# Kernel tuning notes

Measured on AMD Instinct MI355X. Metric: run time of the kernel, lower is better.

## Reference

```python
"""Two-layer hybrid decoder trunk with post-LayerNorm DeepNorm residuals.

Each layer has two sub-layers.

1. Token mixer. Two parallel causal softmax-attention branches read the same normalised stream
   through one combined input projection:
   - forgetting-attention heads (FoX): per-head data-dependent cumulative forget bias, no other
     positional signal;
   - differential-attention heads: two softmax maps per head whose difference weights the values,
     with a learned lambda, per-head RMS sub-norm and the shared T5 relative-position bias.
   Each branch is projected to D_MODEL, the branches are merged by per-channel sigmoid gates
   computed from the input, and one output projection follows.
2. Channel mixer: a dense SwiGLU on even layers and a top-2-of-8 expert SwiGLU on odd layers.

Residual update for each sub-layer: x <- LayerNorm(alpha * x + sublayer(x)).

Input  x: (BATCH, SEQ, D_MODEL) float32
Output  : (BATCH, SEQ, D_MODEL)
"""
import math
import jax, jax.numpy as jnp
from jax import lax
import numpy as np

D_MODEL = 1024
BATCH = 1
SEQ = 16384
DEPTH = 2

HEAD_DIM = 64
FOX_HEADS = 8
FOX_WIDTH = FOX_HEADS * HEAD_DIM
DIFF_HEADS = 4
DIFF_QK_WIDTH = DIFF_HEADS * 2 * HEAD_DIM
DIFF_V_DIM = 2 * HEAD_DIM
DIFF_V_WIDTH = DIFF_HEADS * DIFF_V_DIM
IN_SPLIT_SIZES = (FOX_WIDTH, FOX_WIDTH, FOX_WIDTH, FOX_HEADS, DIFF_QK_WIDTH, DIFF_QK_WIDTH, DIFF_V_WIDTH, D_MODEL, D_MODEL)
IN_SPLIT_POINTS = tuple(int(p) for p in np.cumsum(IN_SPLIT_SIZES)[:-1])
N_IN = int(sum(IN_SPLIT_SIZES))
FOX_V_OFFSET = 2 * FOX_WIDTH
DIFF_V_OFFSET = 3 * FOX_WIDTH + FOX_HEADS + 2 * DIFF_QK_WIDTH
BLOCK_Q = 128
REL_BUCKETS = 32
REL_MAX_DISTANCE = 128
FGATE_BIAS_INIT = 3.0
D_FF = 2816
N_EXPERTS = 8
TOP_K = 2
D_FF_EXPERT = 3584
LN_EPS = 1e-5
SUBLN_EPS = 1e-5
DEEPNORM_ALPHA = (2.0 * DEPTH) ** 0.25
DEEPNORM_BETA = (8.0 * DEPTH) ** -0.25
N_DENSE = (DEPTH + 1) // 2
N_MOE = DEPTH // 2


def layer_norm(x, g, b):
    x32 = x.astype(jnp.float32)
    mu = jnp.mean(x32, axis=-1, keepdims=True)
    xc = x32 - mu
    var = jnp.mean(xc * xc, axis=-1, keepdims=True)
    y = xc * lax.rsqrt(var + LN_EPS) * g.astype(jnp.float32) + b.astype(jnp.float32)
    return y.astype(x.dtype)


def t5_causal_bucket(dist):
    n = jnp.maximum(dist, 0)
    max_exact = REL_BUCKETS // 2
    nf = jnp.maximum(n, 1).astype(jnp.float32)
    log_part = jnp.log(nf / max_exact) / math.log(REL_MAX_DISTANCE / max_exact) * (REL_BUCKETS - max_exact)
    large = jnp.minimum(max_exact + log_part.astype(jnp.int32), REL_BUCKETS - 1)
    return jnp.where(n < max_exact, n, large)


def fox_attention(q, k, v, log_f):
    B, S, H, Dh = q.shape
    nb = S // BLOCK_Q
    scale = Dh ** -0.5
    cum = jnp.cumsum(log_f.astype(jnp.float32), axis=1)
    cum_k = jnp.transpose(cum, (0, 2, 1))
    kpos = jnp.arange(S)
    qb = jnp.moveaxis(q.reshape(B, nb, BLOCK_Q, H, Dh), 1, 0)
    cb = jnp.moveaxis(cum_k.reshape(B, H, nb, BLOCK_Q), 2, 0)

    def block(args):
        i, qi, ci = args
        qpos = i * BLOCK_Q + jnp.arange(BLOCK_Q)
        s = jnp.einsum('bqhd,bkhd->bhqk', qi, k, preferred_element_type=jnp.float32) * scale
        s = s + ci[..., :, None] - cum_k[:, :, None, :]
        s = jnp.where(kpos[None, :] <= qpos[:, None], s, -jnp.inf)
        p = jax.nn.softmax(s, axis=-1)
        return jnp.einsum('bhqk,bkhd->bqhd', p.astype(v.dtype), v, preferred_element_type=jnp.float32)

    out = lax.map(block, (jnp.arange(nb), qb, cb))
    return jnp.moveaxis(out, 0, 1).reshape(B, S, H, Dh)


def diff_attention(q, k, v, lam, rel_bias):
    B, S, H, _, Dh = q.shape
    nb = S // BLOCK_Q
    scale = Dh ** -0.5
    kpos = jnp.arange(S)
    table = rel_bias.astype(jnp.float32)
    qb = jnp.moveaxis(q.reshape(B, nb, BLOCK_Q, H, 2, Dh), 1, 0)

    def block(args):
        i, qi = args
        qpos = i * BLOCK_Q + jnp.arange(BLOCK_Q)
        dist = qpos[:, None] - kpos[None, :]
        bias = jnp.moveaxis(table[t5_causal_bucket(dist)], -1, 0)
        s = jnp.einsum('bqhcd,bkhcd->bhcqk', qi, k, preferred_element_type=jnp.float32) * scale
        s = s + bias[None, :, None]
        s = jnp.where(dist >= 0, s, -jnp.inf)
        p = jax.nn.softmax(s, axis=-1)
        a = p[:, :, 0] - lam * p[:, :, 1]
        return jnp.einsum('bhqk,bkhe->bqhe', a.astype(v.dtype), v, preferred_element_type=jnp.float32)

    out = lax.map(block, (jnp.arange(nb), qb))
    return jnp.moveaxis(out, 0, 1).reshape(B, S, H, v.shape[-1])


def token_mixer(u, w_in, b_f, lq1, lk1, lq2, lk2, subln_g, w_br_fox, w_br_diff, w_out, rel_bias, lam_init):
    B, S, _ = u.shape
    f32 = jnp.float32
    proj = jnp.einsum('bsd,dn->bsn', u, w_in)
    fq, fk, fv, fg, dq, dk, dv, ga, gb = jnp.split(proj, IN_SPLIT_POINTS, axis=-1)
    log_f = jax.nn.log_sigmoid(fg.astype(f32) + b_f.astype(f32))
    y_fox = fox_attention(fq.reshape(B, S, FOX_HEADS, HEAD_DIM), fk.reshape(B, S, FOX_HEADS, HEAD_DIM),
                          fv.reshape(B, S, FOX_HEADS, HEAD_DIM), log_f)
    y_fox = y_fox.reshape(B, S, FOX_WIDTH).astype(u.dtype)
    lam = (jnp.exp(jnp.sum(lq1.astype(f32) * lk1.astype(f32)))
           - jnp.exp(jnp.sum(lq2.astype(f32) * lk2.astype(f32))) + lam_init)
    o = diff_attention(dq.reshape(B, S, DIFF_HEADS, 2, HEAD_DIM), dk.reshape(B, S, DIFF_HEADS, 2, HEAD_DIM),
                       dv.reshape(B, S, DIFF_HEADS, DIFF_V_DIM), lam, rel_bias)
    o = o * lax.rsqrt(jnp.mean(o * o, axis=-1, keepdims=True) + SUBLN_EPS) * subln_g.astype(f32) * (1.0 - lam_init)
    y_diff = o.reshape(B, S, DIFF_V_WIDTH).astype(u.dtype)
    branch_fox = y_fox @ w_br_fox
    branch_diff = y_diff @ w_br_diff
    merged = jax.nn.sigmoid(ga) * branch_fox + jax.nn.sigmoid(gb) * branch_diff
    return merged @ w_out


def swiglu(x, w_gate_up, w_down):
    g, up = jnp.split(x @ w_gate_up, 2, axis=-1)
    return (jax.nn.silu(g) * up) @ w_down


def moe_swiglu(x, w_router, w_gate_up, w_down):
    logits = (x @ w_router).astype(jnp.float32)
    top_v, top_i = lax.top_k(logits, TOP_K)
    gates = jax.nn.softmax(top_v, axis=-1)
    combine = jnp.sum(jax.nn.one_hot(top_i, N_EXPERTS, dtype=jnp.float32) * gates[..., None], axis=-2)
    y = jnp.zeros_like(x)
    for e in range(N_EXPERTS):
        y = y + combine[..., e:e + 1].astype(x.dtype) * swiglu(x, w_gate_up[e], w_down[e])
    return y


def setup_inputs(seed: int = 0) -> dict:
    key = jax.random.key(seed)
    ks = jax.random.split(key, 32)
    f32 = jnp.float32

    def nrm(k, shape, scale):
        return jax.random.normal(k, shape, f32) * scale

    col_scale = np.ones((N_IN,), np.float32)
    col_scale[FOX_V_OFFSET:FOX_V_OFFSET + FOX_WIDTH] = DEEPNORM_BETA
    col_scale[DIFF_V_OFFSET:DIFF_V_OFFSET + DIFF_V_WIDTH] = DEEPNORM_BETA
    w_in = nrm(ks[3], (DEPTH, D_MODEL, N_IN), D_MODEL ** -0.5) * jnp.asarray(col_scale)
    return {
        'x': nrm(ks[0], (BATCH, SEQ, D_MODEL), 1.0),
        'ln_in_g': 1.0 + nrm(ks[1], (D_MODEL,), 0.02),
        'ln_in_b': nrm(ks[2], (D_MODEL,), 0.02),
        'w_in': w_in,
        'b_fgate': FGATE_BIAS_INIT + nrm(ks[4], (DEPTH, FOX_HEADS), 0.5),
        'lam_q1': nrm(ks[5], (DEPTH, HEAD_DIM), 0.1),
        'lam_k1': nrm(ks[6], (DEPTH, HEAD_DIM), 0.1),
        'lam_q2': nrm(ks[7], (DEPTH, HEAD_DIM), 0.1),
        'lam_k2': nrm(ks[8], (DEPTH, HEAD_DIM), 0.1),
        'subln_g': 1.0 + nrm(ks[9], (DEPTH, DIFF_V_DIM), 0.02),
        'w_branch_fox': nrm(ks[10], (DEPTH, FOX_WIDTH, D_MODEL), FOX_WIDTH ** -0.5 * DEEPNORM_BETA),
        'w_branch_diff': nrm(ks[11], (DEPTH, DIFF_V_WIDTH, D_MODEL), DIFF_V_WIDTH ** -0.5 * DEEPNORM_BETA),
        'w_out': nrm(ks[12], (DEPTH, D_MODEL, D_MODEL), D_MODEL ** -0.5 * DEEPNORM_BETA),
        'ln_mix_g': 1.0 + nrm(ks[13], (DEPTH, D_MODEL), 0.02),
        'ln_mix_b': nrm(ks[14], (DEPTH, D_MODEL), 0.02),
        'rel_bias': nrm(ks[15], (REL_BUCKETS, DIFF_HEADS), 0.5),
        'w_ffn_gate_up': nrm(ks[16], (N_DENSE, D_MODEL, 2 * D_FF), D_MODEL ** -0.5 * DEEPNORM_BETA),
        'w_ffn_down': nrm(ks[17], (N_DENSE, D_FF, D_MODEL), D_FF ** -0.5 * DEEPNORM_BETA),
        'w_router': nrm(ks[18], (N_MOE, D_MODEL, N_EXPERTS), D_MODEL ** -0.5),
        'w_expert_gate_up': nrm(ks[19], (N_MOE, N_EXPERTS, D_MODEL, 2 * D_FF_EXPERT), D_MODEL ** -0.5 * DEEPNORM_BETA),
        'w_expert_down': nrm(ks[20], (N_MOE, N_EXPERTS, D_FF_EXPERT, D_MODEL), D_FF_EXPERT ** -0.5 * DEEPNORM_BETA),
        'ln_ffn_g': 1.0 + nrm(ks[21], (DEPTH, D_MODEL), 0.02),
        'ln_ffn_b': nrm(ks[22], (DEPTH, D_MODEL), 0.02),
    }


def reference(x, ln_in_g, ln_in_b, w_in, b_fgate, lam_q1, lam_k1, lam_q2, lam_k2, subln_g,
              w_branch_fox, w_branch_diff, w_out, ln_mix_g, ln_mix_b, rel_bias,
              w_ffn_gate_up, w_ffn_down, w_router, w_expert_gate_up, w_expert_down,
              ln_ffn_g, ln_ffn_b):
    h = layer_norm(x, ln_in_g, ln_in_b)
    for l in range(DEPTH):
        lam_init = 0.8 - 0.6 * math.exp(-0.3 * l)
        mix = token_mixer(h, w_in[l], b_fgate[l], lam_q1[l], lam_k1[l], lam_q2[l], lam_k2[l], subln_g[l],
                          w_branch_fox[l], w_branch_diff[l], w_out[l], rel_bias, lam_init)
        h = layer_norm(DEEPNORM_ALPHA * h + mix, ln_mix_g[l], ln_mix_b[l])
        if l % 2 == 0:
            f = swiglu(h, w_ffn_gate_up[l // 2], w_ffn_down[l // 2])
        else:
            f = moe_swiglu(h, w_router[l // 2], w_expert_gate_up[l // 2], w_expert_down[l // 2])
        h = layer_norm(DEEPNORM_ALPHA * h + f, ln_ffn_g[l], ln_ffn_b[l])
    return h
```

## Files before the change

### kernel.hip

```cpp
#include <hip/hip_runtime.h>
#include <hip/hip_cooperative_groups.h>
#include <hip/hip_bf16.h>
#include <cstdio>
#include <cstdint>
#include <cmath>
namespace cg = cooperative_groups;
namespace pg8 {
#define PG8_LAS __attribute__((address_space(3)))
typedef unsigned short bf16_t;
typedef short bf16x8 __attribute__((ext_vector_type(8)));
typedef float f32x4 __attribute__((ext_vector_type(4)));
typedef unsigned u32x4 __attribute__((ext_vector_type(4)));
constexpr int BM = 256, BK = 64, HALF = 128, HTB = HALF * BK * 2  , STAGE_BYTES = 8 * HTB, NXCD = 8, WGM = 8;

__host__ __device__ __forceinline__ int lds_byte(int r, int c) { const int st = (r >> 4) * 2 + (c >> 5), rr = r & 15, cc = c & 31, ob = rr * 64 + cc * 2; return st * 1024 + (ob ^ (((ob >> 9) & 1) << 5)); }
__host__ __device__ __forceinline__ void stage_rc(int b, int& R, int& C) { const int st = b / 1024, sb = b % 1024, swz = sb ^ (((sb >> 9) & 1) << 5); R = (st >> 1) * 16 + swz / 64; C = (st & 1) * 32 + (swz % 64) / 2; }
__host__ __device__ __forceinline__ int perm32(int rho) { const int n = rho >> 4, i = rho & 15; return 8 * (i >> 2) + 4 * n + (i & 3); }

struct Unit { int pm, pn; int koff = 0; int aux = 0; };
struct Gemm { const bf16_t* A; const bf16_t* Bt; int M, N, K; int ld = 0; };

struct StaticOrder {
    int nM, nN, nwg, G, c;
    __host__ __device__ void init(int M, int N, int G_, int c_) { nM = M / BM; nN = N / BM; nwg = nM * nN; G = G_; c = c_; }
    __host__ __device__ bool next(int i, Unit& u) const {
        const long L = (long)i * G + c; if (L >= nwg) return false;
        int wgid = (int)L; { const int q = nwg / NXCD, r = nwg % NXCD, xcd = wgid % NXCD, off = wgid / NXCD; wgid = (xcd < r ? xcd * (q + 1) : r * (q + 1) + (xcd - r) * q) + off; }
        const int nig = WGM * nN, gid = wgid / nig, fm = gid * WGM, gsz = (nM - fm) < WGM ? (nM - fm) : WGM;
        u.pm = fm + ((wgid % nig) % gsz); u.pn = (wgid % nig) / gsz; return true;
    }
    __device__ __forceinline__ void a_ready(const Unit&) const {}
    __device__ __forceinline__ void done(const Unit&) const {}
};

__device__ __forceinline__ unsigned cvt_pk_bf16(float lo, float hi) { unsigned r; asm volatile("v_cvt_pk_bf16_f32 %0, %1, %2" : "=v"(r) : "v"(lo), "v"(hi)); return r; }
__device__ __forceinline__ float sigm(float x) { return __builtin_amdgcn_rcpf(1.f + __builtin_amdgcn_exp2f(-1.4426950408889634f * x)); }
__device__ __forceinline__ float bf_lo(unsigned w) { return __uint_as_float(w << 16); }
__device__ __forceinline__ float bf_hi(unsigned w) { return __uint_as_float(w & 0xffff0000u); }
constexpr int NPROJ = 5120, M_ROWS = 16384;
struct EpiProj {
    static constexpr bool PERM = true, AFTER_DRAIN = false;
    bf16_t* O; float qscale; unsigned* nrm;
    __device__ __forceinline__ void operator()(const f32x4 (&acc)[2][2][4][2], const Unit& u, int wr, int wc, int fr, int fq) const {
        const int pn = u.pn; const float sc = (pn < 2 || (pn >= 6 && pn < 8)) ? qscale : 1.f; const bool gate = pn >= 12;
        const int row0 = u.pm * BM + wr * 64 + fr;
        const int seg = pn >> 1;
#pragma unroll
        for (int ai = 0; ai < 2; ++ai)
#pragma unroll
            for (int m = 0; m < 4; ++m) { const size_t row = (size_t)(row0 + ai * HALF + m * 16);
#pragma unroll
                for (int bj = 0; bj < 2; ++bj) { f32x4 v0 = acc[ai][bj][m][0], v1 = acc[ai][bj][m][1];
                    if (gate) { v0 = (f32x4){sigm(v0[0]), sigm(v0[1]), sigm(v0[2]), sigm(v0[3])}; v1 = (f32x4){sigm(v1[0]), sigm(v1[1]), sigm(v1[2]), sigm(v1[3])}; }
                    else { v0 = v0 * sc; v1 = v1 * sc; }
                    u32x4 w; w.x = cvt_pk_bf16(v0[0], v0[1]); w.y = cvt_pk_bf16(v0[2], v0[3]); w.z = cvt_pk_bf16(v1[0], v1[1]); w.w = cvt_pk_bf16(v1[2], v1[3]);
                    const int g64 = 4 * (pn & 1) + 2 * bj + (wc >> 1), cin = 32 * (wc & 1) + 8 * fq;
                    bf16_t* dst;
                    if (gate) dst = O + (size_t)6 * 512 * M_ROWS + row * 2048 + (pn - 12) * BM + bj * HALF + wc * 32 + 8 * fq;
                    else if (seg == 5) dst = O + (size_t)5 * 512 * M_ROWS + ((size_t)(g64 >> 1) * M_ROWS + row) * 128 + 64 * (g64 & 1) + cin;
                    else dst = O + (size_t)seg * 512 * M_ROWS + ((size_t)g64 * M_ROWS + row) * 64 + cin;
                    *(u32x4*)dst = w; } }
        if (pn < 4) {
            float mx[2] = {0.f, 0.f};
#pragma unroll
            for (int ai = 0; ai < 2; ++ai)
#pragma unroll
                for (int m = 0; m < 4; ++m)
#pragma unroll
                    for (int bj = 0; bj < 2; ++bj) { const f32x4 v0 = acc[ai][bj][m][0] * sc, v1 = acc[ai][bj][m][1] * sc;
                        float ss = (v0[0] * v0[0] + v0[1] * v0[1]) + (v0[2] * v0[2] + v0[3] * v0[3]) + (v1[0] * v1[0] + v1[1] * v1[1]) + (v1[2] * v1[2] + v1[3] * v1[3]);
                        ss += __shfl_xor(ss, 16); ss += __shfl_xor(ss, 32); mx[bj] = fmaxf(mx[bj], ss); }
#pragma unroll
            for (int bj = 0; bj < 2; ++bj) { float v = mx[bj]; v = fmaxf(v, __shfl_xor(v, 1)); v = fmaxf(v, __shfl_xor(v, 2)); v = fmaxf(v, __shfl_xor(v, 4)); v = fmaxf(v, __shfl_xor(v, 8));
                if (fr == 0 && fq == 0) atomicMax(nrm + (pn >> 1) * 16 + (4 * (pn & 1) + 2 * bj + (wc >> 1)) * 2 + (wc & 1), __float_as_uint(v)); }
        }
    }
};
struct EpiMerge {
    static constexpr bool PERM = true, AFTER_DRAIN = false;
    const bf16_t* proj; float* T; bf16_t* merged;
    __device__ __forceinline__ void operator()(const f32x4 (&acc)[2][2][4][2], const Unit& u, int wr, int wc, int fr, int fq) const {
        const bool second = u.pn >= 4; const int pn = second ? u.pn - 4 : u.pn, pm = second ? u.pm - 64 : u.pm;
        const int row0 = pm * BM + wr * 64 + fr, col0 = pn * BM + wc * 32 + 8 * fq; const int goff = second ? 1024 : 0;
#pragma unroll
        for (int ai = 0; ai < 2; ++ai)
#pragma unroll
            for (int m = 0; m < 4; ++m) { const size_t row = (size_t)(row0 + ai * HALF + m * 16);
#pragma unroll
                for (int bj = 0; bj < 2; ++bj) { const int col = col0 + bj * HALF;
                    const u32x4 gw = *(const u32x4*)(proj + (size_t)6 * 512 * M_ROWS + row * 2048 + goff + col);
                    const f32x4 g0 = (f32x4){bf_lo(gw.x), bf_hi(gw.x), bf_lo(gw.y), bf_hi(gw.y)}, g1 = (f32x4){bf_lo(gw.z), bf_hi(gw.z), bf_lo(gw.w), bf_hi(gw.w)};
                    f32x4 v0 = acc[ai][bj][m][0] * g0, v1 = acc[ai][bj][m][1] * g1; bf16_t* mp = merged + row * 1024 + col;
                    if (second) { const u32x4 tw = *(const u32x4*)mp;
                        v0 = v0 + (f32x4){bf_lo(tw.x), bf_hi(tw.x), bf_lo(tw.y), bf_hi(tw.y)}; v1 = v1 + (f32x4){bf_lo(tw.z), bf_hi(tw.z), bf_lo(tw.w), bf_hi(tw.w)}; }
                    u32x4 w; w.x = cvt_pk_bf16(v0[0], v0[1]); w.y = cvt_pk_bf16(v0[2], v0[3]); w.z = cvt_pk_bf16(v1[0], v1[1]); w.w = cvt_pk_bf16(v1[2], v1[3]);
                    *(u32x4*)mp = w; }
                asm volatile("" ::: "memory"); }
    }
};
struct PrevLN { const float* src; const float* stats; const float* g; const float* b; };
struct EpiResid {
    static constexpr bool PERM = false, AFTER_DRAIN = false;
    PrevLN p; float* z; float alpha;
    __device__ __forceinline__ void operator()(const f32x4 (&acc)[2][2][4][2], const Unit& u, int wr, int wc, int fr, int fq) const {
        int row0 = u.pm * BM + wr * 64 + fr, col0 = u.pn * BM + wc * 32 + 4 * fq; asm volatile("" : "+v"(row0), "+v"(col0));
        typedef float f32x2v __attribute__((ext_vector_type(2)));
#pragma unroll
        for (int ai = 0; ai < 2; ++ai)
#pragma unroll
            for (int m = 0; m < 4; ++m) { const int row = row0 + ai * HALF + m * 16; const size_t ro = (size_t)row * 1024 + col0; const f32x2v st = *(const f32x2v*)(p.stats + 2 * row);
#pragma unroll
                for (int bj = 0; bj < 2; ++bj)
#pragma unroll
                    for (int n = 0; n < 2; ++n) { const int c = col0 + bj * HALF + n * 16; const size_t off = ro + bj * HALF + n * 16;
                        const f32x4 sv = *(const f32x4*)(p.src + off), gv = *(const f32x4*)(p.g + c), bv = *(const f32x4*)(p.b + c);
                        const f32x4 hv = (sv - st.x) * st.y * gv + bv; *(f32x4*)(z + off) = hv * alpha + acc[ai][bj][m][n]; }
                asm volatile("" ::: "memory"); }
    }
};
struct EpiSwiglu {
    static constexpr bool PERM = true, AFTER_DRAIN = false;
    bf16_t* O; int ldo; int nper;
    __device__ __forceinline__ void operator()(const f32x4 (&acc)[2][2][4][2], const Unit& u, int wr, int wc, int fr, int fq) const {
        const int pnl = u.pn % nper; const int row0 = u.pm * BM + wr * 64 + fr, col0 = pnl * HALF + wc * 32 + 8 * fq;
#pragma unroll
        for (int ai = 0; ai < 2; ++ai)
#pragma unroll
            for (int m = 0; m < 4; ++m) { const f32x4 g0 = acc[ai][0][m][0], g1 = acc[ai][0][m][1], u0 = acc[ai][1][m][0], u1 = acc[ai][1][m][1]; float r[8];
#pragma unroll
                for (int i = 0; i < 4; ++i) { r[i] = g0[i] * sigm(g0[i]) * u0[i]; r[4 + i] = g1[i] * sigm(g1[i]) * u1[i]; }
                u32x4 w; w.x = cvt_pk_bf16(r[0], r[1]); w.y = cvt_pk_bf16(r[2], r[3]); w.z = cvt_pk_bf16(r[4], r[5]); w.w = cvt_pk_bf16(r[6], r[7]);
                *(u32x4*)(O + (size_t)(row0 + ai * HALF + m * 16) * ldo + col0) = w; }
    }
};
struct EpiStoreF32 {
    static constexpr bool PERM = false, AFTER_DRAIN = false;
    float* O; int nper;
    __device__ __forceinline__ void operator()(const f32x4 (&acc)[2][2][4][2], const Unit& u, int wr, int wc, int fr, int fq) const {
        const int pnl = u.pn % nper; const int row0 = u.pm * BM + wr * 64 + fr, col0 = pnl * BM + wc * 32 + 4 * fq;
#pragma unroll
        for (int ai = 0; ai < 2; ++ai)
#pragma unroll
            for (int m = 0; m < 4; ++m) { const size_t ro = (size_t)(row0 + ai * HALF + m * 16) * 1024 + col0;
#pragma unroll
                for (int bj = 0; bj < 2; ++bj)
#pragma unroll
                    for (int n = 0; n < 2; ++n) *(f32x4*)(O + ro + bj * HALF + n * 16) = acc[ai][bj][m][n]; }
    }
};
__device__ __forceinline__ void map_unit(int L, int nM, int nN, Unit& u) {
    const int nwg = nM * nN; int wgid = L; { const int q = nwg / NXCD, r = nwg % NXCD, xcd = wgid % NXCD, off = wgid / NXCD; wgid = (xcd < r ? xcd * (q + 1) : r * (q + 1) + (xcd - r) * q) + off; }
    const int nig = WGM * nN, gid = wgid / nig, fm = gid * WGM, gsz = (nM - fm) < WGM ? (nM - fm) : WGM;
    u.pm = fm + ((wgid % nig) % gsz); u.pn = (wgid % nig) / gsz;
}
__device__ __forceinline__ int main_units(int nwg, int G) { const int full = (nwg / G) * G, r = nwg - full; return (r > 0 && r <= G / 8 && full > 0) ? full : nwg; }
constexpr int TAIL_KS = 7, TAIL_K = 512;
typedef int i32x4 __attribute__((ext_vector_type(4)));
struct TableOrder {
    const i32x4* t; int n, G, c;
    __device__ bool next(int i, Unit& u) const { const int j = i * G + c; if (j >= n) return false; const i32x4 e = t[j]; u.pm = e.x; u.pn = e.y; u.koff = e.z; u.aux = e.w; return true; }
    __device__ __forceinline__ void a_ready(const Unit&) const {}
    __device__ __forceinline__ void done(const Unit&) const {}
};
struct EpiStoreTail {
    static constexpr bool PERM = false, AFTER_DRAIN = false;
    float* part;
    __device__ __forceinline__ void operator()(const f32x4 (&acc)[2][2][4][2], const Unit& u, int wr, int wc, int fr, int fq) const {
        float* base = part + (size_t)u.aux * 65536;
        int row0 = wr * 64 + fr, col0 = wc * 32 + 4 * fq; asm volatile("" : "+v"(row0), "+v"(col0));
#pragma unroll
        for (int ai = 0; ai < 2; ++ai)
#pragma unroll
            for (int m = 0; m < 4; ++m) { const size_t ro = (size_t)(row0 + ai * HALF + m * 16) * 256 + col0;
#pragma unroll
                for (int bj = 0; bj < 2; ++bj)
#pragma unroll
                    for (int n = 0; n < 2; ++n) *(f32x4*)(base + ro + bj * HALF + n * 16) = acc[ai][bj][m][n]; }
    }
};
struct MergeOrder {
    StaticOrder b;
    __device__ bool next(int i, Unit& u) const { if (!b.next(i >> 1, u)) return false; if (i & 1) { u.pm += 64; u.pn += 4; } return true; }
    __device__ __forceinline__ void a_ready(const Unit&) const {}
    __device__ __forceinline__ void done(const Unit&) const {}
};
struct MoeOrder {
    StaticOrder b; const int* te; int nper;
    __device__ bool next(int i, Unit& u) const { if (!b.next(i, u)) return false; u.pn += te[u.pm] * nper; return true; }
    __device__ __forceinline__ void a_ready(const Unit&) const {}
    __device__ __forceinline__ void done(const Unit&) const {}
};

template <class Epi, class Sched, bool ALIGN_EPI = false, bool SP2 = false>
__device__ __forceinline__ void gemm_phase(PG8_LAS unsigned char* lds, const Gemm g, const Sched& S, const Epi& E) {
    int tid = threadIdx.x; asm volatile("" : "+v"(tid)); const int wid = __builtin_amdgcn_readfirstlane(tid >> 6), lane = tid & 63, wr = wid >> 2, wc = wid & 3, fr = lane & 15, fq = lane >> 4;
    const int K = g.K, nt = K / BK, LD = g.ld ? g.ld : g.K;
    unsigned voffA[2], voffB[2];
#pragma unroll
    for (int i = 0; i < 2; ++i) { int R, C; stage_rc(tid * 16 + i * 8192, R, C); const int Rb = Epi::PERM ? ((R & ~31) + perm32(R & 31)) : R;
        voffA[i] = (unsigned)(R * LD + C) * 2u; voffB[i] = (unsigned)(Rb * LD + C) * 2u; }
    const unsigned kstep = (unsigned)(BK * 2);
    const unsigned hstep = (unsigned)HALF * LD * 2;
    const unsigned tstep = 2 * hstep;
    const unsigned ldsw = (unsigned)wid * 1024u;
    const int aoff = lds_byte(wr * 64 + fr, fq * 8), boff = lds_byte(wc * 32 + fr, fq * 8);
#define PG8_SA(b, h) (((b) * 2 + (h)) * HTB)
#define PG8_SB(b, h) ((4 + (b) * 2 + (h)) * HTB)
    const __amdgpu_buffer_rsrc_t rs_voffA = __builtin_amdgcn_make_buffer_rsrc((void*)g.A, 0, 0x7fffffff, 0x00020000);
    const __amdgpu_buffer_rsrc_t rs_voffB = __builtin_amdgcn_make_buffer_rsrc((void*)g.Bt, 0, 0x7fffffff, 0x00020000);
#define PG8_STAGE(bufoff, gbase, voff) do { _Pragma("unroll") for (int _i = 0; _i < 2; ++_i) \
        __builtin_amdgcn_raw_ptr_buffer_load_lds(rs_##voff, (PG8_LAS unsigned*)(lds + (bufoff) + ldsw + _i * 8192), 16, (int)(voff)[_i], (int)(gbase), 0, 0); } while (0)
#define PG8_LDA(dst, b, h) do { _Pragma("unroll") for (int m = 0; m < 4; ++m) _Pragma("unroll") for (int k = 0; k < 2; ++k) dst[m][k] = *(const PG8_LAS bf16x8*)(lds + PG8_SA(b, h) + aoff + m * 2048 + k * 1024); } while (0)
#define PG8_LDB(dst, b, h) do { _Pragma("unroll") for (int n = 0; n < 2; ++n) _Pragma("unroll") for (int k = 0; k < 2; ++k) dst[n][k] = *(const PG8_LAS bf16x8*)(lds + PG8_SB(b, h) + boff + n * 2048 + k * 1024); } while (0)
#define PG8_MMA(ai, bj, At, Bt) do { __builtin_amdgcn_s_setprio(1); _Pragma("unroll") for (int m = 0; m < 4; ++m) _Pragma("unroll") for (int n = 0; n < 2; ++n) _Pragma("unroll") for (int k = 0; k < 2; ++k) \
        acc[ai][bj][m][n] = __builtin_amdgcn_mfma_f32_16x16x32_bf16(Bt[n][k], At[m][k], acc[ai][bj][m][n], 0, 0, 0); __builtin_amdgcn_s_setprio(0); } while (0)
#define PG8_WAIT_V(n) asm volatile("s_waitcnt vmcnt(" #n ")" ::: "memory")
#define PG8_WAIT_L(n) asm volatile("s_waitcnt lgkmcnt(" #n ")" ::: "memory")
#define PG8_BAR __builtin_amdgcn_s_barrier()
#define PG8_SCHED __builtin_amdgcn_sched_barrier(0)
    Unit cur, nxt; int ui = 0;
    if (!S.next(0, cur)) return;
    f32x4 acc[2][2][4][2];
#pragma unroll
    for (int a = 0; a < 2; ++a)
#pragma unroll
        for (int b = 0; b < 2; ++b)
#pragma unroll
            for (int m = 0; m < 4; ++m)
#pragma unroll
                for (int n = 0; n < 2; ++n) acc[a][b][m][n] = (f32x4){0.f, 0.f, 0.f, 0.f};
    bf16x8 At[4][2], B0[2][2], B1[2][2];
    unsigned cA = (unsigned)cur.pm * tstep + (unsigned)cur.koff * 2u, cB = (unsigned)cur.pn * tstep + (unsigned)cur.koff * 2u;
    S.a_ready(cur);
    if constexpr (SP2) {
        PG8_STAGE(PG8_SB(0, 0), cB, voffB); PG8_STAGE(PG8_SB(0, 1), cB + hstep, voffB); PG8_STAGE(PG8_SA(0, 0), cA, voffA); PG8_STAGE(PG8_SA(0, 1), cA + hstep, voffA);
        if (wr == 1) PG8_BAR;
        PG8_WAIT_V(2); PG8_BAR;
        PG8_STAGE(PG8_SB(1, 0), cB + kstep, voffB); PG8_STAGE(PG8_SA(1, 0), cA + kstep, voffA); PG8_STAGE(PG8_SB(1, 1), cB + hstep + kstep, voffB);
        PG8_WAIT_V(6); PG8_BAR;
    } else {
        PG8_STAGE(PG8_SB(0, 0), cB, voffB); PG8_STAGE(PG8_SA(0, 0), cA, voffA); PG8_STAGE(PG8_SB(0, 1), cB + hstep, voffB); PG8_STAGE(PG8_SA(0, 1), cA + hstep, voffA);
        if (wr == 1) PG8_BAR;
        PG8_WAIT_V(4); PG8_BAR;
        PG8_STAGE(PG8_SB(1, 0), cB + kstep, voffB); PG8_STAGE(PG8_SA(1, 0), cA + kstep, voffA); PG8_STAGE(PG8_SB(1, 1), cB + hstep + kstep, voffB);
        PG8_WAIT_V(6); PG8_BAR;
    }
    for (;;) {
        const bool has_next = S.next(ui + 1, nxt);
        const unsigned nA = has_next ? (unsigned)nxt.pm * tstep + (unsigned)nxt.koff * 2u : cA, nB = has_next ? (unsigned)nxt.pn * tstep + (unsigned)nxt.koff * 2u : cB;
        for (int t = 0; t < nt; t += 2) {
            const bool last = (t == nt - 2);
            const unsigned a1 = cA + (unsigned)(t + 1) * kstep;
            const unsigned a2 = last ? nA : cA + (unsigned)(t + 2) * kstep, b2 = last ? nB : cB + (unsigned)(t + 2) * kstep;
            const unsigned a3 = a2 + kstep, b3 = b2 + kstep;
            if (last && has_next) S.a_ready(nxt);
            if constexpr (SP2) {
            PG8_LDB(B0, 0, 0); PG8_LDB(B1, 0, 1); PG8_SCHED; PG8_LDA(At, 0, 0); PG8_STAGE(PG8_SA(1, 1), a1 + hstep, voffA);
            PG8_WAIT_V(8); PG8_WAIT_L(0); PG8_BAR; PG8_MMA(0, 0, At, B0); PG8_MMA(0, 1, At, B1); PG8_BAR; PG8_SCHED;
            PG8_LDA(At, 0, 1); PG8_STAGE(PG8_SB(0, 0), b2, voffB); PG8_STAGE(PG8_SB(0, 1), b2 + hstep, voffB); PG8_STAGE(PG8_SA(0, 0), a2, voffA);
            PG8_WAIT_V(8); PG8_WAIT_L(0); PG8_BAR; PG8_MMA(1, 0, At, B0); PG8_MMA(1, 1, At, B1); PG8_BAR; PG8_SCHED;
            PG8_LDB(B0, 1, 0); PG8_LDB(B1, 1, 1); PG8_SCHED; PG8_LDA(At, 1, 0); PG8_STAGE(PG8_SA(0, 1), a2 + hstep, voffA);
            PG8_WAIT_V(8); PG8_WAIT_L(0); PG8_BAR; PG8_MMA(0, 0, At, B0); PG8_MMA(0, 1, At, B1); PG8_BAR; PG8_SCHED;
            PG8_LDA(At, 1, 1); PG8_STAGE(PG8_SB(1, 0), b3, voffB); PG8_STAGE(PG8_SB(1, 1), b3 + hstep, voffB); PG8_STAGE(PG8_SA(1, 0), a3, voffA);
            PG8_WAIT_V(8); PG8_WAIT_L(0); PG8_BAR; PG8_MMA(1, 0, At, B0); PG8_MMA(1, 1, At, B1); PG8_BAR; PG8_SCHED;
            } else {
            PG8_LDB(B0, 0, 0); PG8_SCHED; PG8_LDA(At, 0, 0); PG8_STAGE(PG8_SA(1, 1), a1 + hstep, voffA);
            PG8_WAIT_L(8); PG8_BAR; PG8_WAIT_L(0); PG8_MMA(0, 0, At, B0); PG8_BAR; PG8_SCHED;
            PG8_LDB(B1, 0, 1); PG8_STAGE(PG8_SB(0, 0), b2, voffB);
            PG8_BAR; PG8_WAIT_L(0); PG8_MMA(0, 1, At, B1); PG8_BAR;
            PG8_LDA(At, 0, 1); PG8_STAGE(PG8_SA(0, 0), a2, voffA);
            PG8_BAR; PG8_WAIT_L(0); PG8_MMA(1, 0, At, B0); PG8_BAR; PG8_SCHED;
            PG8_STAGE(PG8_SB(0, 1), b2 + hstep, voffB);
            PG8_WAIT_V(6); PG8_BAR; PG8_MMA(1, 1, At, B1); PG8_BAR;
            PG8_LDB(B0, 1, 0); PG8_SCHED; PG8_LDA(At, 1, 0); PG8_STAGE(PG8_SA(0, 1), a2 + hstep, voffA);
            PG8_WAIT_L(8); PG8_BAR; PG8_WAIT_L(0); PG8_MMA(0, 0, At, B0); PG8_BAR; PG8_SCHED;
            PG8_LDB(B1, 1, 1); PG8_STAGE(PG8_SB(1, 0), b3, voffB);
            PG8_BAR; PG8_WAIT_L(0); PG8_MMA(0, 1, At, B1); PG8_BAR;
            PG8_LDA(At, 1, 1); PG8_STAGE(PG8_SA(1, 0), a3, voffA);
            PG8_BAR; PG8_WAIT_L(0); PG8_MMA(1, 0, At, B0); PG8_BAR; PG8_SCHED;
            PG8_STAGE(PG8_SB(1, 1), b3 + hstep, voffB);
            PG8_WAIT_V(6); PG8_BAR; PG8_MMA(1, 1, At, B1); PG8_BAR;
            }
        }
        if constexpr (ALIGN_EPI) { if (wr == 0) PG8_BAR; }
        if constexpr (!Epi::AFTER_DRAIN) { E(acc, cur, wr, wc, fr, fq); S.done(cur); }
        if (!has_next) break;
#pragma unroll
        for (int a = 0; a < 2; ++a)
#pragma unroll
            for (int b = 0; b < 2; ++b)
#pragma unroll
                for (int m = 0; m < 4; ++m)
#pragma unroll
                    for (int n = 0; n < 2; ++n) acc[a][b][m][n] = (f32x4){0.f, 0.f, 0.f, 0.f};
        cur = nxt; cA = nA; cB = nB; ++ui;
        if constexpr (ALIGN_EPI) { if (wr == 1) PG8_BAR; }
    }
    PG8_WAIT_V(0);
    if constexpr (!ALIGN_EPI) { if (wr == 0) PG8_BAR; }
    PG8_BAR;
    if constexpr (Epi::AFTER_DRAIN) { E.fused(acc, cur, wr, wc, fr, fq, lds, wid, lane); S.done(cur); }
#undef PG8_SA
#undef PG8_SB
#undef PG8_STAGE
#undef PG8_LDA
#undef PG8_LDB
#undef PG8_MMA
#undef PG8_WAIT_V
#undef PG8_WAIT_L
#undef PG8_BAR
#undef PG8_SCHED
}
}
namespace attn_body {
#ifdef NOBIAS
constexpr bool NOBIAS_=true;
#else
constexpr bool NOBIAS_=false;
#endif
using bf16=__hip_bfloat16;
using bf16x8=__attribute__((ext_vector_type(8)))short;
using s16x4=__attribute__((ext_vector_type(4)))short;
using f32x16=__attribute__((ext_vector_type(16)))float;
using u32x4=__attribute__((ext_vector_type(4)))unsigned;
constexpr int SEQ=16384,D=64,PITCH=64,OPITCH=512;
constexpr int NW=8,QBLK=32,QB=QBLK*NW,KVBLK=64,NQB=SEQ/QB;
__device__ __forceinline__ int crow(int r,int hi){return (r&3)+8*(r>>2)+4*hi;}
#define SBAR() __builtin_amdgcn_sched_barrier(0)
__device__ __forceinline__ void cmask(f32x16&p0,f32x16&p1,int jb,int qrel,int hi){
  const float NEG=-INFINITY; int kb=64*jb+4*hi;
  #pragma unroll
  for(int r=0;r<16;++r){int kv=kb+(r&3)+8*(r>>2); if(kv>qrel)p0[r]=NEG; if(kv+32>qrel)p1[r]=NEG;}
}

typedef float f32x4a __attribute__((ext_vector_type(4)));
__device__ __forceinline__ void biasf(f32x16&p0,f32x16&p1,const __attribute__((address_space(3))) float*p){
  #pragma unroll
  for(int j=0;j<4;++j){ const f32x4a a=*(const __attribute__((address_space(3))) f32x4a*)(p+8*j), b=*(const __attribute__((address_space(3))) f32x4a*)(p+32+8*j);
    p0[4*j]+=a[0];p0[4*j+1]+=a[1];p0[4*j+2]+=a[2];p0[4*j+3]+=a[3]; p1[4*j]+=b[0];p1[4*j+1]+=b[1];p1[4*j+2]+=b[2];p1[4*j+3]+=b[3];
    asm volatile("":"+v"(p0),"+v"(p1)); __builtin_amdgcn_sched_barrier(0); }
}
__device__ __forceinline__ void biasd(f32x16&p0,f32x16&p1,const __attribute__((address_space(3))) float*lut,int base){
  #pragma unroll
  for(int r=0;r<16;++r){ const int d0=base-((r&3)+8*(r>>2)); unsigned i0=(unsigned)d0; i0=i0>127u?127u:i0; unsigned i1=(unsigned)(d0-32); i1=i1>127u?127u:i1; p0[r]+=lut[i0]; p1[r]+=lut[i1];
    if((r&3)==3){ asm volatile("":"+v"(p0),"+v"(p1)); __builtin_amdgcn_sched_barrier(0); } }
}
typedef float f32x2a __attribute__((ext_vector_type(2)));
__device__ __forceinline__ void submh(f32x16&p0,f32x16&p1,float mh){ const f32x2a m2={mh,mh};
  #pragma unroll
  for(int r=0;r<16;r+=2){ f32x2a a={p0[r],p0[r+1]}, b={p1[r],p1[r+1]}; a=a-m2; b=b-m2; p0[r]=a[0];p0[r+1]=a[1];p1[r]=b[0];p1[r+1]=b[1]; }
}
constexpr int NSLOT=3, SLOTB=8192;
constexpr int LDS_K=0, LDS_V=NSLOT*SLOTB, LDS_WS=2*NSLOT*SLOTB, LDS_OST=LDS_WS+NW*64*4, LDS_KB=LDS_OST+NW*4096, LDS_CNT=LDS_KB+SEQ*4, LDS_BYTES=LDS_CNT+64;
constexpr float C2=0.125f*1.4426950408889634f;
__device__ __forceinline__ void glds16(const void*gsrc,unsigned lds_dst){unsigned keep;
  asm volatile("s_mov_b32 %0, m0\n\ts_mov_b32 m0, %2\n\ts_nop 0\n\tglobal_load_lds_dwordx4 %1, off\n\ts_mov_b32 m0, %0":"=&s"(keep):"v"(gsrc),"s"(lds_dst):"memory");}
__device__ __forceinline__ float max3f(float a,float b,float c){float r;asm("v_max3_f32 %0, %1, %2, %3":"=v"(r):"v"(a),"v"(b),"v"(c));return r;}
__device__ __forceinline__ float max2f(float a,float b){float r;asm("v_max_f32_e32 %0, %1, %2":"=v"(r):"v"(a),"v"(b));return r;}
__device__ __forceinline__ float fadd_s(float a,float b){float r;asm("v_add_f32_e32 %0, %1, %2":"=v"(r):"v"(a),"v"(b));return r;}
__device__ __forceinline__ float fsub_s(float a,float b){float r;asm("v_sub_f32_e32 %0, %1, %2":"=v"(r):"v"(a),"v"(b));return r;}
typedef float f32x2_t __attribute__((ext_vector_type(2))); typedef __bf16 bf16x2_t __attribute__((ext_vector_type(2)));
__device__ __forceinline__ unsigned cvtpk_s(float lo,float hi){f32x2_t v={lo,hi};bf16x2_t b=__builtin_convertvector(v,bf16x2_t);return __builtin_bit_cast(unsigned,b);}
#define WAIT_BAR(N) asm volatile("s_waitcnt vmcnt(" #N ") lgkmcnt(0)\n\ts_barrier":::"memory")

__device__ __forceinline__ void qkt(f32x16&p0,f32x16&p1,const char*Kslot,const bf16x8*qr,const f32x16&negm,int r32,int hi){
  const char*kb=Kslot+hi*1024+r32*16;
  #pragma unroll
  for(int d0=0;d0<4;++d0){
    const bf16x8 b0=*reinterpret_cast<const bf16x8*>(kb+d0*2048);
    const bf16x8 b1=*reinterpret_cast<const bf16x8*>(kb+d0*2048+512);
    if(d0==0){p0=__builtin_amdgcn_mfma_f32_32x32x16_bf16(b0,qr[0],negm,0,0,0);p1=__builtin_amdgcn_mfma_f32_32x32x16_bf16(b1,qr[0],negm,0,0,0);}
    else{p0=__builtin_amdgcn_mfma_f32_32x32x16_bf16(b0,qr[d0],p0,0,0,0);p1=__builtin_amdgcn_mfma_f32_32x32x16_bf16(b1,qr[d0],p1,0,0,0);}}
}
typedef __attribute__((address_space(3))) const char* lds_cptr;
typedef short v4i16_t __attribute__((ext_vector_type(4)));
__device__ __forceinline__ void kload8(bf16x8*kf,lds_cptr kp){
  kf[0]=*(const __attribute__((address_space(3))) bf16x8*)(kp);      kf[1]=*(const __attribute__((address_space(3))) bf16x8*)(kp+512);
  kf[2]=*(const __attribute__((address_space(3))) bf16x8*)(kp+2048); kf[3]=*(const __attribute__((address_space(3))) bf16x8*)(kp+2560);
  kf[4]=*(const __attribute__((address_space(3))) bf16x8*)(kp+4096); kf[5]=*(const __attribute__((address_space(3))) bf16x8*)(kp+4608);
  kf[6]=*(const __attribute__((address_space(3))) bf16x8*)(kp+6144); kf[7]=*(const __attribute__((address_space(3))) bf16x8*)(kp+6656);
}
__device__ __forceinline__ void kload2(bf16x8*kf,lds_cptr kp,int j){ kf[2*j]=*(const __attribute__((address_space(3))) bf16x8*)(kp+j*2048); kf[2*j+1]=*(const __attribute__((address_space(3))) bf16x8*)(kp+j*2048+512); }
__device__ __forceinline__ s16x4 vtr(lds_cptr p){ return __builtin_bit_cast(s16x4,__builtin_amdgcn_ds_read_tr16_b64_v4i16((__attribute__((address_space(3))) v4i16_t*)p)); }
__device__ __forceinline__ float rowmax(const f32x16&p0,const f32x16&p1){
  float a=max3f(p0[0],p0[1],p1[0]),b=max3f(p0[2],p0[3],p1[1]);a=max3f(a,p1[2],p1[3]);
  #pragma unroll
  for(int r=4;r<16;r+=4){a=max3f(a,p0[r],p0[r+1]);b=max3f(b,p0[r+2],p0[r+3]);a=max3f(a,p1[r],p1[r+1]);b=max3f(b,p1[r+2],p1[r+3]);}
  const float m=max2f(a,b);
  auto rr=__builtin_amdgcn_permlane32_swap(__float_as_uint(m),__float_as_uint(m),false,false);
  return max2f(__uint_as_float(rr[0]),__uint_as_float(rr[1]));
}
__device__ __forceinline__ void pv(f32x16*o,int vb,bf16x8 pa0,bf16x8 pa1,bf16x8 pa2,bf16x8 pa3){
  #pragma unroll
  for(int d0=0;d0<2;++d0){s16x4 lo[4],hi[4];
    #pragma unroll
    for(int ks=0;ks<4;++ks){
      asm volatile("ds_read_b64_tr_b16 %0,%1 offset:%c2":"=&v"(lo[ks]):"v"(vb),"i"(d0*4096+ks*1024):"memory");
      asm volatile("ds_read_b64_tr_b16 %0,%1 offset:%c2":"=&v"(hi[ks]):"v"(vb),"i"(d0*4096+ks*1024+512):"memory");}
    asm volatile("s_waitcnt lgkmcnt(0)":::"memory");SBAR();
    #define PK(k) (bf16x8){lo[k][0],lo[k][1],lo[k][2],lo[k][3],hi[k][0],hi[k][1],hi[k][2],hi[k][3]}
    o[d0]=__builtin_amdgcn_mfma_f32_32x32x16_bf16(pa0,PK(0),o[d0],0,0,0);
    o[d0]=__builtin_amdgcn_mfma_f32_32x32x16_bf16(pa1,PK(1),o[d0],0,0,0);
    o[d0]=__builtin_amdgcn_mfma_f32_32x32x16_bf16(pa2,PK(2),o[d0],0,0,0);
    o[d0]=__builtin_amdgcn_mfma_f32_32x32x16_bf16(pa3,PK(3),o[d0],0,0,0);
    #undef PK
  }
}

#ifndef ATTN_STORE16
#define ATTN_STORE16(p,v) (*(u32x4*)(p)=(v))
#endif
template<int MODE,int THRL> __device__ __forceinline__ void attn_unit(int qb,const bf16*Q,const bf16*__restrict__ K,const bf16*__restrict__ V,bf16*O,const float*__restrict__ cum,const float*__restrict__ relb,const float thr,char*shm){
  int tid=threadIdx.x; asm volatile("":"+v"(tid)); const int lane=tid&63,r32=lane&31,hi=lane>>5; const int wid=__builtin_amdgcn_readfirstlane(tid>>6);
  const int q0=qb*QB;
  const bf16*Qw=Q+(long)(q0+wid*QBLK)*PITCH;
  typedef __attribute__((address_space(3))) float* lds_fptr;
  const lds_fptr kb3=(lds_fptr)(__attribute__((address_space(3))) char*)shm+LDS_KB/4;
  if constexpr(MODE==0){ const float cref=cum[q0]; for(int i=tid;i<q0+QB;i+=NW*64)kb3[i]=(cref-cum[i])*1.4426950408889634f; }
  int tskip=0;
  if constexpr(MODE==0){
    asm volatile("s_waitcnt lgkmcnt(0)\n\ts_barrier":::"memory");
    const int ntf=(q0+QB)/KVBLK; const int c=(tid<ntf)?(kb3[64*tid+63]<=-thr?1:0):0;
    const int cnt=__popcll(__ballot(c));
    const __attribute__((address_space(3))) int* cw=(const __attribute__((address_space(3))) int*)((__attribute__((address_space(3))) char*)shm+LDS_CNT);
    if(lane==0)((__attribute__((address_space(3))) int*)cw)[wid]=cnt;
    asm volatile("s_waitcnt lgkmcnt(0)\n\ts_barrier":::"memory");
    tskip=(cw[0]+cw[1]+cw[2]+cw[3])&~1; tskip=__builtin_amdgcn_readfirstlane(tskip);
  }
  else { if(tid<128){ int bk=tid; if(tid>=16){ bk=16+(int)(__logf((float)tid*(1.f/16.f))/2.0794415416798357f*16.f); bk=bk>31?31:bk; } kb3[tid]=(relb[bk*4]-relb[31*4])*1.4426950408889634f; } }
  const unsigned lds0=(unsigned)(uintptr_t)shm;
  float*wsf=(float*)(shm+LDS_WS)+wid*64;
  const bf16*Kh=K+(long)tskip*KVBLK*PITCH,*Vh=V+(long)tskip*KVBLK*PITCH; const lds_fptr kbt=kb3+64*tskip;
  const bf16*ksrc=Kh+(long)lane*PITCH+wid*8;
  const bf16*vsrc=Vh+(long)(16*(wid&3)+(lane>>2))*PITCH+(wid>>2)*32+(lane&3)*8;
  const unsigned kdst=lds0+LDS_K+wid*1024, vdst=lds0+LDS_V+wid*1024;
  #define DMA_K(t,slot) glds16(ksrc+(long)(t)*KVBLK*PITCH,(unsigned)__builtin_amdgcn_readfirstlane(kdst+(slot)))
  #define DMA_V(t,slot) glds16(vsrc+(long)(t)*KVBLK*PITCH,(unsigned)__builtin_amdgcn_readfirstlane(vdst+(slot)))
  const int vb0=(int)(lds0+LDS_V)+((lane>>4)&1)*32+(lane&3)*8+(4*hi+((lane&15)>>2))*64;
  const char*Kbase=shm+LDS_K; bf16x8 kf[8];
  const lds_cptr shm3=(lds_cptr)shm; const lds_cptr kp0=shm3+LDS_K+hi*1024+r32*16; const lds_cptr vp0=shm3+LDS_V+((lane>>4)&1)*32+(lane&3)*8+(4*hi+((lane&15)>>2))*64;
  const int NT=(q0+QB)/KVBLK-tskip;
  DMA_K(0,0);DMA_V(0,0);DMA_K(1,SLOTB);
  bf16x8 qr[4];
  #pragma unroll
  for(int d0=0;d0<4;++d0)qr[d0]=*reinterpret_cast<const bf16x8*>(&Qw[(long)r32*PITCH+d0*16+hi*8]);
  float mhat=0.f,l_reg=0.f;f32x16 o[2];o[0]=f32x16{};o[1]=f32x16{};const f32x16 z16=f32x16{};
  const int qrel=wid*QBLK+r32;
  #define CMASK(P0,P1,t) do{int jb_=(t)-(NT-4); if(jb_>=0)cmask(P0,P1,jb_,qrel,hi);}while(0)
  #define BIAS(P0,P1,t) do{ if constexpr(NOBIAS_) {} else if constexpr(MODE==0){ biasf(P0,P1,kbt+(64*(t)+4*hi)); } else { biasd(P0,P1,kb3,qrel-64*((t)-(NT-4))-4*hi); } }while(0)
  bool resc=false;
  #define START(P0,P1) do{ const float rm=rowmax(P0,P1); resc=false; \
    { const float dl=rm; mhat=fadd_s(mhat,dl); \
      _Pragma("unroll") for(int r=0;r<16;++r){P0[r]=fsub_s(P0[r],dl);P1[r]=fsub_s(P1[r],dl);} \
      } \
    _Pragma("unroll") for(int r=0;r<16;++r)P0[r]=__builtin_amdgcn_exp2f(P0[r]); }while(0)
  #define RESC() do{ if(resc){ asm volatile("s_waitcnt lgkmcnt(0)":::"memory"); \
      _Pragma("unroll") for(int d_=0;d_<2;++d_) _Pragma("unroll") for(int r=0;r<16;++r)o[d_][r]*=wsf[crow(r,hi)]; } }while(0)
  f32x16 pA0,pA1,pB0,pB1;
  int sl_prev=0,sl_cur=0,sl_next=SLOTB;
  #define ROT() do{sl_prev=sl_cur;sl_cur=sl_next;sl_next=(sl_next==(NSLOT-1)*SLOTB)?0:sl_next+SLOTB;}while(0)
  DMA_K(2,2*SLOTB);
  WAIT_BAR(3);
  qkt(pA0,pA1,Kbase,qr,z16,r32,hi);asm volatile("s_nop 15\n\ts_nop 7":"+v"(pA0),"+v"(pA1));BIAS(pA0,pA1,0);CMASK(pA0,pA1,0);
  START(pA0,pA1);
  _Pragma("unroll") for(int r=0;r<16;++r)pA1[r]=__builtin_amdgcn_exp2f(pA1[r]);
  WAIT_BAR(0);
  DMA_K(3,0);DMA_V(1,SLOTB);
  ROT();
  kload8(kf,kp0+sl_cur);
  WAIT_BAR(2);
  s16x4 vlo[8],vhi[8]; u32x4 pw0,pw1,pw2,pw3;
  #define PKW(P,B) cvtpk_s(P[B],P[B+1])
  #define PAF(k) __builtin_bit_cast(bf16x8,pw##k)
  #define VFR(i) (bf16x8){vlo[i][0],vlo[i][1],vlo[i][2],vlo[i][3],vhi[i][0],vhi[i][1],vhi[i][2],vhi[i][3]}
  #define PIN(x) asm volatile("":"+v"(x))
  #define MX3(a,b,c) __builtin_fmaxf(__builtin_fmaxf((a),(b)),(c))
  #define GAPA(MF,A0,A1,A2,A3,W0,W1,PW) do{ MF; sacc+=A0; sacc+=A1; sacc+=A2; sacc+=A3; PIN(sacc); W0; W1; PIN(PW); SBAR(); }while(0)
  #define EX(v) __builtin_amdgcn_exp2f(v)
  #define GAPB(MF,X,B) do{ MF; X[B]=EX(X[B]); X[B+1]=EX(X[B+1]); X[B+2]=EX(X[B+2]); X[B+3]=EX(X[B+3]); PIN(X); SBAR(); }while(0)
  #define VRD(i) do{ vlo[i]=vtr(vp_+(((i)>>2)*4096+((i)&3)*1024)); vhi[i]=vtr(vp_+(((i)>>2)*4096+((i)&3)*1024+512)); }while(0)
  #define KRD(G,j) do{ if(G){ kload2(kf,kp0+sl_next,j); SBAR(); } }while(0)
  #define STEP(C0,C1,P0,P1,t,GK,GV,GL) do{ SBAR(); \
    const lds_cptr vp_=vp0+sl_prev; \
    VRD(0); SBAR(); float sacc=(P0[0]+P0[1]); \
    GAPA(C0=__builtin_amdgcn_mfma_f32_32x32x16_bf16(kf[0],qr[0],z16,0,0,0), P0[2],P0[3],P0[4],P0[5],     pw0[0]=PKW(P0,0), pw0[1]=PKW(P0,2), pw0); \
    VRD(4); SBAR(); GAPA(C1=__builtin_amdgcn_mfma_f32_32x32x16_bf16(kf[1],qr[0],z16,0,0,0), P0[6],P0[7],P0[8],P0[9],     pw0[2]=PKW(P0,4), pw0[3]=PKW(P0,6), pw0); \
    VRD(1); SBAR(); GAPA(C0=__builtin_amdgcn_mfma_f32_32x32x16_bf16(kf[2],qr[1],C0,0,0,0),   P0[10],P0[11],P0[12],P0[13], pw1[0]=PKW(P0,8), pw1[1]=PKW(P0,10), pw1); \
    VRD(5); SBAR(); GAPA(C1=__builtin_amdgcn_mfma_f32_32x32x16_bf16(kf[3],qr[1],C1,0,0,0),   P0[14],P0[15],P1[0],P1[1],   pw1[2]=PKW(P0,12),pw1[3]=PKW(P0,14), pw1); \
    VRD(2); SBAR(); GAPA(C0=__builtin_amdgcn_mfma_f32_32x32x16_bf16(kf[4],qr[2],C0,0,0,0),   P1[2],P1[3],P1[4],P1[5],     pw2[0]=PKW(P1,0), pw2[1]=PKW(P1,2), pw2); \
    VRD(6); SBAR(); GAPA(C1=__builtin_amdgcn_mfma_f32_32x32x16_bf16(kf[5],qr[2],C1,0,0,0),   P1[6],P1[7],P1[8],P1[9],     pw2[2]=PKW(P1,4), pw2[3]=PKW(P1,6), pw2); \
    VRD(3); SBAR(); GAPA(C0=__builtin_amdgcn_mfma_f32_32x32x16_bf16(kf[6],qr[3],C0,0,0,0),   P1[10],P1[11],P1[12],P1[13], pw3[0]=PKW(P1,8), pw3[1]=PKW(P1,10), pw3); \
    VRD(7); SBAR(); GAPA(C1=__builtin_amdgcn_mfma_f32_32x32x16_bf16(kf[7],qr[3],C1,0,0,0),   P1[14],P1[15],0.f,0.f,       pw3[2]=PKW(P1,12),pw3[3]=PKW(P1,14), pw3); \
    l_reg+=sacc; \
    if(GK){DMA_K((t)+3,sl_cur);} if(GV){DMA_V((t)+1,sl_next);} \
    BIAS(C0,C1,t); CMASK(C0,C1,t); submh(C0,C1,mhat); \
    { float a=MX3(C0[0],C0[1],C1[0]),b=MX3(C0[2],C0[3],C1[1]); a=MX3(a,C1[2],C1[3]); \
      _Pragma("unroll") for(int r=4;r<16;r+=4){a=MX3(a,C0[r],C0[r+1]);b=MX3(b,C0[r+2],C0[r+3]);a=MX3(a,C1[r],C1[r+1]);b=MX3(b,C1[r+2],C1[r+3]);} \
      float rm=__builtin_fmaxf(a,b); { auto rr=__builtin_amdgcn_permlane32_swap(__float_as_uint(rm),__float_as_uint(rm),false,false); rm=__builtin_fmaxf(__uint_as_float(rr[0]),__uint_as_float(rr[1])); } \
      resc=false; \
      if(__builtin_expect(__any(rm>(float)THRL),0)){ const float dl=__builtin_fmaxf(rm,0.f); mhat+=dl; \
        _Pragma("unroll") for(int r=0;r<16;++r){C0[r]-=dl;C1[r]-=dl;} \
        const float f=__builtin_amdgcn_exp2f(-dl); l_reg*=f; if(hi==0)wsf[r32]=f; resc=true; } } \
    SBAR(); \
    GAPB(o[0]=__builtin_amdgcn_mfma_f32_32x32x16_bf16(PAF(0),VFR(0),o[0],0,0,0), C0,0); \
    GAPB(o[1]=__builtin_amdgcn_mfma_f32_32x32x16_bf16(PAF(0),VFR(4),o[1],0,0,0), C0,4); \
    KRD(GL,0); GAPB(o[0]=__builtin_amdgcn_mfma_f32_32x32x16_bf16(PAF(1),VFR(1),o[0],0,0,0), C0,8); \
    KRD(GL,1); GAPB(o[1]=__builtin_amdgcn_mfma_f32_32x32x16_bf16(PAF(1),VFR(5),o[1],0,0,0), C0,12); \
    KRD(GL,2); GAPB(o[0]=__builtin_amdgcn_mfma_f32_32x32x16_bf16(PAF(2),VFR(2),o[0],0,0,0), C1,0); \
    KRD(GL,3); GAPB(o[1]=__builtin_amdgcn_mfma_f32_32x32x16_bf16(PAF(2),VFR(6),o[1],0,0,0), C1,4); \
    GAPB(o[0]=__builtin_amdgcn_mfma_f32_32x32x16_bf16(PAF(3),VFR(3),o[0],0,0,0), C1,8); \
    GAPB(o[1]=__builtin_amdgcn_mfma_f32_32x32x16_bf16(PAF(3),VFR(7),o[1],0,0,0), C1,12); \
    }while(0)
  int t=1;
  #undef CMASK
  #define CMASK(P0,P1,t) do{}while(0)
  #undef BIAS
  #define BIAS(P0,P1,t) do{ if constexpr(NOBIAS_) {} else if constexpr(MODE==0){ biasf(P0,P1,kbt+(64*(t)+4*hi)); } }while(0)
  constexpr int NEAR=(MODE==1)?7:5;
  for(;t+NEAR<NT;t+=2){
    STEP(pB0,pB1,pA0,pA1,t,true,true,true);     WAIT_BAR(2); RESC(); ROT();
    STEP(pA0,pA1,pB0,pB1,t+1,true,true,true);   WAIT_BAR(2); RESC(); ROT();
  }
  #undef CMASK
  #define CMASK(P0,P1,t) do{int jb_=(t)-(NT-4); if(jb_>=0)cmask(P0,P1,jb_,qrel,hi);}while(0)
  #undef BIAS
  #define BIAS(P0,P1,t) do{ if constexpr(NOBIAS_) {} else if constexpr(MODE==0){ biasf(P0,P1,kbt+(64*(t)+4*hi)); } else { biasd(P0,P1,kb3,qrel-64*((t)-(NT-4))-4*hi); } }while(0)
  #define ENDW(tt) do{ if((tt)+3<NT){WAIT_BAR(2);} else if((tt)+2<NT){WAIT_BAR(1);} else {WAIT_BAR(0);} }while(0)
  for(;t+1<NT;t+=2){
    STEP(pB0,pB1,pA0,pA1,t,(t+3<NT),(t+1<NT),(t+1<NT));       ENDW(t);   RESC(); ROT();
    STEP(pA0,pA1,pB0,pB1,t+1,(t+4<NT),(t+2<NT),(t+2<NT));     ENDW(t+1); RESC(); ROT();
  }
  STEP(pB0,pB1,pA0,pA1,NT-1,false,false,false); RESC();
  { float sacc=pB0[0]+pB0[1]; _Pragma("unroll") for(int r=2;r<16;++r)sacc+=pB0[r]; _Pragma("unroll") for(int r=0;r<16;++r)sacc+=pB1[r]; l_reg+=sacc;
    pw0=(u32x4){PKW(pB0,0),PKW(pB0,2),PKW(pB0,4),PKW(pB0,6)};pw1=(u32x4){PKW(pB0,8),PKW(pB0,10),PKW(pB0,12),PKW(pB0,14)};pw2=(u32x4){PKW(pB1,0),PKW(pB1,2),PKW(pB1,4),PKW(pB1,6)};pw3=(u32x4){PKW(pB1,8),PKW(pB1,10),PKW(pB1,12),PKW(pB1,14)};
    SBAR(); pv(o,vb0+sl_cur,PAF(0),PAF(1),PAF(2),PAF(3)); }
  #undef PKW
  #undef PAF
  #undef VFR
  #undef PIN
  #undef MX3
  #undef GAPA
  #undef GAPB
  #undef EX
  #undef VRD
  #undef KRD
  #undef STEP
  #undef ENDW
  {auto rr=__builtin_amdgcn_permlane32_swap(__float_as_uint(l_reg),__float_as_uint(l_reg),false,false);l_reg=__uint_as_float(rr[0])+__uint_as_float(rr[1]);}
  if(hi==0)wsf[32+r32]=l_reg;asm volatile("s_waitcnt lgkmcnt(0)":::"memory");
  float rli[16];
  #pragma unroll
  for(int r=0;r<16;++r)rli[r]=__builtin_amdgcn_rcpf(wsf[32+crow(r,hi)]);
  bf16*Ow=O+(long)(q0+wid*QBLK)*OPITCH;
  { bf16*stg=(bf16*)(shm+LDS_OST)+wid*2048;
    #pragma unroll
    for(int r=0;r<16;++r){const int orow=crow(r,hi);
      #pragma unroll
      for(int d0=0;d0<2;++d0)stg[orow*64+d0*32+r32]=__float2bfloat16(o[d0][r]*rli[r]);}
    asm volatile("s_waitcnt lgkmcnt(0)":::"memory");
    #pragma unroll
    for(int i=0;i<4;++i){const int row=i*8+(lane>>3),ch=lane&7; const u32x4 v=*(const u32x4*)(stg+row*64+ch*8); ATTN_STORE16(Ow+(long)row*OPITCH+ch*8,v);} }
  asm volatile("s_waitcnt lgkmcnt(0)\n\ts_barrier":::"memory");
  #undef DMA_K
  #undef DMA_V
  #undef CMASK
  #undef BIAS
  #undef START
  #undef RESC
  #undef ROT
}
template<int THRL> __device__ __forceinline__ void attn_unit_d(int qb,const bf16*Q,const bf16*__restrict__ K,const bf16*__restrict__ V,bf16*O,const float*__restrict__ cum,const float*__restrict__ relb,const float thr,char*shm){
  int tid=threadIdx.x; asm volatile("":"+v"(tid)); const int lane=tid&63,r32=lane&31,hi=lane>>5; const int wid=__builtin_amdgcn_readfirstlane(tid>>6);
  constexpr int MODE=1; constexpr int VSLOT=16384; constexpr int LDS_WS=LDS_V+NSLOT*VSLOT, LDS_OST=LDS_WS+NW*64*4, LDS_KB=LDS_OST+NW*4096; static_assert(LDS_KB+512<=LDS_BYTES,"lds");
  const int q0=qb*QB;
  const bf16*Qw=Q+(long)(q0+wid*QBLK)*PITCH;
  typedef __attribute__((address_space(3))) float* lds_fptr;
  const lds_fptr kb3=(lds_fptr)(__attribute__((address_space(3))) char*)shm+LDS_KB/4;
  if constexpr(MODE==0){ const float cref=cum[q0]; for(int i=tid;i<q0+QB;i+=NW*64)kb3[i]=(cref-cum[i])*1.4426950408889634f; }
  int tskip=0;
  if constexpr(MODE==0){
    asm volatile("s_waitcnt lgkmcnt(0)\n\ts_barrier":::"memory");
    const int ntf=(q0+QB)/KVBLK; const int c=(tid<ntf)?(kb3[64*tid+63]<=-thr?1:0):0;
    const int cnt=__popcll(__ballot(c));
    const __attribute__((address_space(3))) int* cw=(const __attribute__((address_space(3))) int*)((__attribute__((address_space(3))) char*)shm+LDS_CNT);
    if(lane==0)((__attribute__((address_space(3))) int*)cw)[wid]=cnt;
    asm volatile("s_waitcnt lgkmcnt(0)\n\ts_barrier":::"memory");
    tskip=(cw[0]+cw[1]+cw[2]+cw[3])&~1; tskip=__builtin_amdgcn_readfirstlane(tskip);
  }
  else { if(tid<128){ int bk=tid; if(tid>=16){ bk=16+(int)(__logf((float)tid*(1.f/16.f))/2.0794415416798357f*16.f); bk=bk>31?31:bk; } kb3[tid]=(relb[bk*4]-relb[31*4])*1.4426950408889634f; } }
  const unsigned lds0=(unsigned)(uintptr_t)shm;
  float*wsf=(float*)(shm+LDS_WS)+wid*64;
  const bf16*Kh=K+(long)tskip*KVBLK*PITCH,*Vh=V+(long)tskip*KVBLK*PITCH; const lds_fptr kbt=kb3+64*tskip;
  const bf16*ksrc=Kh+(long)lane*PITCH+wid*8;
  constexpr int VPITCH=128;
  const bf16*vsrc=Vh+(long)(16*(wid&3)+(lane>>2))*VPITCH+(wid>>2)*32+(lane&3)*8;
  const unsigned kdst=lds0+LDS_K+wid*1024, vdst=lds0+LDS_V+wid*1024;
  #define DMA_K(t,slot) glds16(ksrc+(long)(t)*KVBLK*PITCH,(unsigned)__builtin_amdgcn_readfirstlane(kdst+(slot)))
  #define DMA_V(t,slot) do{ glds16(vsrc+(long)(t)*KVBLK*VPITCH,(unsigned)__builtin_amdgcn_readfirstlane(vdst+(slot))); glds16(vsrc+64+(long)(t)*KVBLK*VPITCH,(unsigned)__builtin_amdgcn_readfirstlane(vdst+8192+(slot))); }while(0)
  const int vb0=(int)(lds0+LDS_V)+((lane>>4)&1)*32+(lane&3)*8+(4*hi+((lane&15)>>2))*64;
  const char*Kbase=shm+LDS_K; bf16x8 kf[8];
  const lds_cptr shm3=(lds_cptr)shm; const lds_cptr kp0=shm3+LDS_K+hi*1024+r32*16; const lds_cptr vp0=shm3+LDS_V+((lane>>4)&1)*32+(lane&3)*8+(4*hi+((lane&15)>>2))*64;
  const int NT=(q0+QB)/KVBLK-tskip;
  DMA_K(0,0);DMA_V(0,0);DMA_K(1,SLOTB);
  bf16x8 qr[4];
  #pragma unroll
  for(int d0=0;d0<4;++d0)qr[d0]=*reinterpret_cast<const bf16x8*>(&Qw[(long)r32*PITCH+d0*16+hi*8]);
  float mhat=0.f,l_reg=0.f;f32x16 o[4];o[0]=f32x16{};o[1]=f32x16{};o[2]=f32x16{};o[3]=f32x16{};const f32x16 z16=f32x16{};
  const int qrel=wid*QBLK+r32;
  #define CMASK(P0,P1,t) do{int jb_=(t)-(NT-4); if(jb_>=0)cmask(P0,P1,jb_,qrel,hi);}while(0)
  #define BIAS(P0,P1,t) do{ if constexpr(NOBIAS_) {} else if constexpr(MODE==0){ biasf(P0,P1,kbt+(64*(t)+4*hi)); } else { biasd(P0,P1,kb3,qrel-64*((t)-(NT-4))-4*hi); } }while(0)
  bool resc=false;
  #define START(P0,P1) do{ const float rm=rowmax(P0,P1); resc=false; \
    { const float dl=rm; mhat=fadd_s(mhat,dl); \
      _Pragma("unroll") for(int r=0;r<16;++r){P0[r]=fsub_s(P0[r],dl);P1[r]=fsub_s(P1[r],dl);} \
      } \
    _Pragma("unroll") for(int r=0;r<16;++r)P0[r]=__builtin_amdgcn_exp2f(P0[r]); }while(0)
  #define RESC() do{ if(resc){ asm volatile("s_waitcnt lgkmcnt(0)":::"memory"); \
      _Pragma("unroll") for(int d_=0;d_<4;++d_) _Pragma("unroll") for(int r=0;r<16;++r)o[d_][r]*=wsf[crow(r,hi)]; } }while(0)
  f32x16 pA0,pA1,pB0,pB1;
  int sl_prev=0,sl_cur=0,sl_next=SLOTB;
  #define ROT() do{sl_prev=sl_cur;sl_cur=sl_next;sl_next=(sl_next==(NSLOT-1)*SLOTB)?0:sl_next+SLOTB;}while(0)
  DMA_K(2,2*SLOTB);
  WAIT_BAR(4);
  qkt(pA0,pA1,Kbase,qr,z16,r32,hi);asm volatile("s_nop 15\n\ts_nop 7":"+v"(pA0),"+v"(pA1));BIAS(pA0,pA1,0);CMASK(pA0,pA1,0);
  START(pA0,pA1);
  _Pragma("unroll") for(int r=0;r<16;++r)pA1[r]=__builtin_amdgcn_exp2f(pA1[r]);
  WAIT_BAR(0);
  DMA_K(3,0);DMA_V(1,VSLOT);
  ROT();
  kload8(kf,kp0+sl_cur);
  WAIT_BAR(3);
  s16x4 vlo[8],vhi[8]; u32x4 pw0,pw1,pw2,pw3;
  #define PKW(P,B) cvtpk_s(P[B],P[B+1])
  #define PAF(k) __builtin_bit_cast(bf16x8,pw##k)
  #define VFR(i) (bf16x8){vlo[i][0],vlo[i][1],vlo[i][2],vlo[i][3],vhi[i][0],vhi[i][1],vhi[i][2],vhi[i][3]}
  #define PIN(x) asm volatile("":"+v"(x))
  #define MX3(a,b,c) __builtin_fmaxf(__builtin_fmaxf((a),(b)),(c))
  #define GAPA(MF,A0,A1,A2,A3,W0,W1,PW) do{ MF; sacc+=A0; sacc+=A1; sacc+=A2; sacc+=A3; PIN(sacc); W0; W1; PIN(PW); SBAR(); }while(0)
  #define EX(v) __builtin_amdgcn_exp2f(v)
  #define GAPB(MF,X,B) do{ MF; X[B]=EX(X[B]); X[B+1]=EX(X[B+1]); PIN(X); SBAR(); }while(0)
  #define VRD2(i) do{ vlo[i]=vtr(vp_+(8192+((i)>>2)*4096+((i)&3)*1024)); vhi[i]=vtr(vp_+(8192+((i)>>2)*4096+((i)&3)*1024+512)); }while(0)
  #define VRD(i) do{ vlo[i]=vtr(vp_+(((i)>>2)*4096+((i)&3)*1024)); vhi[i]=vtr(vp_+(((i)>>2)*4096+((i)&3)*1024+512)); }while(0)
  #define KRD(G,j) do{ if(G){ kload2(kf,kp0+sl_next,j); SBAR(); } }while(0)
  #define STEP(C0,C1,P0,P1,t,GK,GV,GL) do{ SBAR(); \
    const lds_cptr vp_=vp0+2*sl_prev; \
    VRD(0); SBAR(); float sacc=(P0[0]+P0[1]); \
    GAPA(C0=__builtin_amdgcn_mfma_f32_32x32x16_bf16(kf[0],qr[0],z16,0,0,0), P0[2],P0[3],P0[4],P0[5],     pw0[0]=PKW(P0,0), pw0[1]=PKW(P0,2), pw0); \
    VRD(4); SBAR(); GAPA(C1=__builtin_amdgcn_mfma_f32_32x32x16_bf16(kf[1],qr[0],z16,0,0,0), P0[6],P0[7],P0[8],P0[9],     pw0[2]=PKW(P0,4), pw0[3]=PKW(P0,6), pw0); \
    VRD(1); SBAR(); GAPA(C0=__builtin_amdgcn_mfma_f32_32x32x16_bf16(kf[2],qr[1],C0,0,0,0),   P0[10],P0[11],P0[12],P0[13], pw1[0]=PKW(P0,8), pw1[1]=PKW(P0,10), pw1); \
    VRD(5); SBAR(); GAPA(C1=__builtin_amdgcn_mfma_f32_32x32x16_bf16(kf[3],qr[1],C1,0,0,0),   P0[14],P0[15],P1[0],P1[1],   pw1[2]=PKW(P0,12),pw1[3]=PKW(P0,14), pw1); \
    VRD(2); SBAR(); GAPA(C0=__builtin_amdgcn_mfma_f32_32x32x16_bf16(kf[4],qr[2],C0,0,0,0),   P1[2],P1[3],P1[4],P1[5],     pw2[0]=PKW(P1,0), pw2[1]=PKW(P1,2), pw2); \
    VRD(6); SBAR(); GAPA(C1=__builtin_amdgcn_mfma_f32_32x32x16_bf16(kf[5],qr[2],C1,0,0,0),   P1[6],P1[7],P1[8],P1[9],     pw2[2]=PKW(P1,4), pw2[3]=PKW(P1,6), pw2); \
    VRD(3); SBAR(); GAPA(C0=__builtin_amdgcn_mfma_f32_32x32x16_bf16(kf[6],qr[3],C0,0,0,0),   P1[10],P1[11],P1[12],P1[13], pw3[0]=PKW(P1,8), pw3[1]=PKW(P1,10), pw3); \
    VRD(7); SBAR(); GAPA(C1=__builtin_amdgcn_mfma_f32_32x32x16_bf16(kf[7],qr[3],C1,0,0,0),   P1[14],P1[15],0.f,0.f,       pw3[2]=PKW(P1,12),pw3[3]=PKW(P1,14), pw3); \
    l_reg+=sacc; \
    if(GK){DMA_K((t)+3,sl_cur);} if(GV){DMA_V((t)+1,2*sl_next);} \
    BIAS(C0,C1,t); CMASK(C0,C1,t); submh(C0,C1,mhat); \
    { float a=MX3(C0[0],C0[1],C1[0]),b=MX3(C0[2],C0[3],C1[1]); a=MX3(a,C1[2],C1[3]); \
      _Pragma("unroll") for(int r=4;r<16;r+=4){a=MX3(a,C0[r],C0[r+1]);b=MX3(b,C0[r+2],C0[r+3]);a=MX3(a,C1[r],C1[r+1]);b=MX3(b,C1[r+2],C1[r+3]);} \
      float rm=__builtin_fmaxf(a,b); { auto rr=__builtin_amdgcn_permlane32_swap(__float_as_uint(rm),__float_as_uint(rm),false,false); rm=__builtin_fmaxf(__uint_as_float(rr[0]),__uint_as_float(rr[1])); } \
      resc=false; \
      if(__builtin_expect(__any(rm>(float)THRL),0)){ const float dl=__builtin_fmaxf(rm,0.f); mhat+=dl; \
        _Pragma("unroll") for(int r=0;r<16;++r){C0[r]-=dl;C1[r]-=dl;} \
        const float f=__builtin_amdgcn_exp2f(-dl); l_reg*=f; if(hi==0)wsf[r32]=f; resc=true; } } \
    SBAR(); \
    GAPB(o[0]=__builtin_amdgcn_mfma_f32_32x32x16_bf16(PAF(0),VFR(0),o[0],0,0,0), C0,0);  VRD2(0); SBAR(); \
    GAPB(o[1]=__builtin_amdgcn_mfma_f32_32x32x16_bf16(PAF(0),VFR(4),o[1],0,0,0), C0,2);  VRD2(4); SBAR(); \
    KRD(GL,0); GAPB(o[0]=__builtin_amdgcn_mfma_f32_32x32x16_bf16(PAF(1),VFR(1),o[0],0,0,0), C0,4);  VRD2(1); SBAR(); \
    KRD(GL,1); GAPB(o[1]=__builtin_amdgcn_mfma_f32_32x32x16_bf16(PAF(1),VFR(5),o[1],0,0,0), C0,6);  VRD2(5); SBAR(); \
    KRD(GL,2); GAPB(o[0]=__builtin_amdgcn_mfma_f32_32x32x16_bf16(PAF(2),VFR(2),o[0],0,0,0), C0,8);  VRD2(2); SBAR(); \
    KRD(GL,3); GAPB(o[1]=__builtin_amdgcn_mfma_f32_32x32x16_bf16(PAF(2),VFR(6),o[1],0,0,0), C0,10); VRD2(6); SBAR(); \
    GAPB(o[0]=__builtin_amdgcn_mfma_f32_32x32x16_bf16(PAF(3),VFR(3),o[0],0,0,0), C0,12); VRD2(3); SBAR(); \
    GAPB(o[1]=__builtin_amdgcn_mfma_f32_32x32x16_bf16(PAF(3),VFR(7),o[1],0,0,0), C0,14); VRD2(7); SBAR(); \
    GAPB(o[2]=__builtin_amdgcn_mfma_f32_32x32x16_bf16(PAF(0),VFR(0),o[2],0,0,0), C1,0); \
    GAPB(o[3]=__builtin_amdgcn_mfma_f32_32x32x16_bf16(PAF(0),VFR(4),o[3],0,0,0), C1,2); \
    GAPB(o[2]=__builtin_amdgcn_mfma_f32_32x32x16_bf16(PAF(1),VFR(1),o[2],0,0,0), C1,4); \
    GAPB(o[3]=__builtin_amdgcn_mfma_f32_32x32x16_bf16(PAF(1),VFR(5),o[3],0,0,0), C1,6); \
    GAPB(o[2]=__builtin_amdgcn_mfma_f32_32x32x16_bf16(PAF(2),VFR(2),o[2],0,0,0), C1,8); \
    GAPB(o[3]=__builtin_amdgcn_mfma_f32_32x32x16_bf16(PAF(2),VFR(6),o[3],0,0,0), C1,10); \
    GAPB(o[2]=__builtin_amdgcn_mfma_f32_32x32x16_bf16(PAF(3),VFR(3),o[2],0,0,0), C1,12); \
    GAPB(o[3]=__builtin_amdgcn_mfma_f32_32x32x16_bf16(PAF(3),VFR(7),o[3],0,0,0), C1,14); \
    }while(0)
  int t=1;
  #undef CMASK
  #define CMASK(P0,P1,t) do{}while(0)
  #undef BIAS
  #define BIAS(P0,P1,t) do{ if constexpr(NOBIAS_) {} else if constexpr(MODE==0){ biasf(P0,P1,kbt+(64*(t)+4*hi)); } }while(0)
  constexpr int NEAR=(MODE==1)?7:5;
  for(;t+NEAR<NT;t+=2){
    STEP(pB0,pB1,pA0,pA1,t,true,true,true);     WAIT_BAR(3); RESC(); ROT();
    STEP(pA0,pA1,pB0,pB1,t+1,true,true,true);   WAIT_BAR(3); RESC(); ROT();
  }
  #undef CMASK
  #define CMASK(P0,P1,t) do{int jb_=(t)-(NT-4); if(jb_>=0)cmask(P0,P1,jb_,qrel,hi);}while(0)
  #undef BIAS
  #define BIAS(P0,P1,t) do{ if constexpr(NOBIAS_) {} else if constexpr(MODE==0){ biasf(P0,P1,kbt+(64*(t)+4*hi)); } else { biasd(P0,P1,kb3,qrel-64*((t)-(NT-4))-4*hi); } }while(0)
  #define ENDW(tt) do{ if((tt)+3<NT){WAIT_BAR(3);} else if((tt)+2<NT){WAIT_BAR(2);} else {WAIT_BAR(0);} }while(0)
  for(;t+1<NT;t+=2){
    STEP(pB0,pB1,pA0,pA1,t,(t+3<NT),(t+1<NT),(t+1<NT));       ENDW(t);   RESC(); ROT();
    STEP(pA0,pA1,pB0,pB1,t+1,(t+4<NT),(t+2<NT),(t+2<NT));     ENDW(t+1); RESC(); ROT();
  }
  STEP(pB0,pB1,pA0,pA1,NT-1,false,false,false); RESC();
  { float sacc=pB0[0]+pB0[1]; _Pragma("unroll") for(int r=2;r<16;++r)sacc+=pB0[r]; _Pragma("unroll") for(int r=0;r<16;++r)sacc+=pB1[r]; l_reg+=sacc;
    pw0=(u32x4){PKW(pB0,0),PKW(pB0,2),PKW(pB0,4),PKW(pB0,6)};pw1=(u32x4){PKW(pB0,8),PKW(pB0,10),PKW(pB0,12),PKW(pB0,14)};pw2=(u32x4){PKW(pB1,0),PKW(pB1,2),PKW(pB1,4),PKW(pB1,6)};pw3=(u32x4){PKW(pB1,8),PKW(pB1,10),PKW(pB1,12),PKW(pB1,14)};
    SBAR(); pv(o,vb0+2*sl_cur,PAF(0),PAF(1),PAF(2),PAF(3)); pv(o+2,vb0+2*sl_cur+8192,PAF(0),PAF(1),PAF(2),PAF(3)); }
  #undef PKW
  #undef PAF
  #undef VFR
  #undef PIN
  #undef MX3
  #undef GAPA
  #undef GAPB
  #undef EX
  #undef VRD
  #undef VRD2
  #undef KRD
  #undef STEP
  #undef ENDW
  {auto rr=__builtin_amdgcn_permlane32_swap(__float_as_uint(l_reg),__float_as_uint(l_reg),false,false);l_reg=__uint_as_float(rr[0])+__uint_as_float(rr[1]);}
  if(hi==0)wsf[32+r32]=l_reg;asm volatile("s_waitcnt lgkmcnt(0)":::"memory");
  float rli[16];
  #pragma unroll
  for(int r=0;r<16;++r)rli[r]=__builtin_amdgcn_rcpf(wsf[32+crow(r,hi)]);
  bf16*Ow=O+(long)(q0+wid*QBLK)*OPITCH;
  { bf16*stg=(bf16*)(shm+LDS_OST)+wid*2048;
    #pragma unroll
    for(int ps=0;ps<2;++ps){
      #pragma unroll
      for(int r=0;r<16;++r){const int orow=crow(r,hi);
        #pragma unroll
        for(int d0=0;d0<2;++d0)stg[orow*64+d0*32+r32]=__float2bfloat16(o[2*ps+d0][r]*rli[r]);}
      asm volatile("s_waitcnt lgkmcnt(0)":::"memory");
      #pragma unroll
      for(int i=0;i<4;++i){const int row=i*8+(lane>>3),ch=lane&7; const u32x4 v=*(const u32x4*)(stg+row*64+ch*8); ATTN_STORE16(Ow+(long)row*OPITCH+ps*64+ch*8,v);}
      asm volatile("s_waitcnt lgkmcnt(0)":::"memory"); } }
  asm volatile("s_waitcnt lgkmcnt(0)\n\ts_barrier":::"memory");
  #undef DMA_K
  #undef DMA_V
  #undef CMASK
  #undef BIAS
  #undef START
  #undef RESC
  #undef ROT
}
constexpr int ATTN_LDS_BYTES=LDS_BYTES;
#undef SBAR
#undef WAIT_BAR
}
#define LAS __attribute__((address_space(3)))
typedef unsigned short bf16;
typedef unsigned v4u __attribute__((ext_vector_type(4)));
typedef unsigned v2u __attribute__((ext_vector_type(2)));
typedef float f32x4 __attribute__((ext_vector_type(4)));
constexpr int NWAVES = 8, NT = 512;
constexpr int M = 16384, DMODEL = 1024, NIN = 5128, NPROJ = 5120, DFF = 2816, DFFE = 3584, NEXP = 8;
constexpr float LN_EPS = 1e-5f, SUBLN_EPS = 1e-5f, ALPHA = 1.4142135623730951f  , LOG2E = 1.4426950408889634f;
constexpr size_t MiB = 1u << 20;
constexpr size_t WS_CTL = 0;
constexpr size_t WS_BAR = 16384;
constexpr size_t WS_LOGF = 1 * MiB, WS_CUM = 2 * MiB, WS_EIDX = 3 * MiB, WS_GW = 3 * MiB + 256 * 1024, WS_POS = 3 * MiB + 512 * 1024, WS_TILEE = 3 * MiB + 768 * 1024;
constexpr size_t WS_STATS = 4 * MiB;
constexpr size_t WS_WIN = 16 * MiB, WS_WBR = 36 * MiB, WS_WO = 40 * MiB, WS_WGU = 44 * MiB, WS_WDN = 55 * MiB, WS_WEGU = 61 * MiB, WS_WEDN = 173 * MiB;
constexpr size_t WS_H = 229 * MiB, WS_HB = 293 * MiB;
constexpr size_t WS_PROJ = 325 * MiB, WS_YATT = 485 * MiB, WS_ODIFF = 517 * MiB, WS_T = 549 * MiB, WS_MERGED = 613 * MiB, WS_Z = 645 * MiB, WS_ACT = 709 * MiB;
constexpr size_t WS_XS = 325 * MiB, WS_ACTS = 393 * MiB, WS_YS = 709 * MiB, WS_END = 845 * MiB;
constexpr int MAXP = 2 * M + NEXP * 256;
static_assert(WS_XS + (size_t)MAXP * 1024 * 2 <= WS_ACTS && WS_ACTS + (size_t)MAXP * DFFE * 2 <= WS_Z && WS_YS + (size_t)MAXP * 1024 * 4 <= WS_END, "moe overlay");
static_assert(WS_PROJ + (size_t)M * NPROJ * 2 <= WS_YATT && WS_ACT + (size_t)M * DFF * 2 <= WS_END, "ws map");
constexpr int LDS_BYTES = attn_body::LDS_BYTES + 1024;
static_assert(attn_body::LDS_BYTES >= pg8::STAGE_BYTES && LDS_BYTES <= 163840, "lds");

__device__ __forceinline__ unsigned f2bf(float f) { unsigned u = __builtin_bit_cast(unsigned, f); return (u + 0x7fffu + ((u >> 16) & 1u)) >> 16; }
__device__ __forceinline__ unsigned pk2(float lo, float hi) { return f2bf(lo) | (f2bf(hi) << 16); }
__device__ __forceinline__ float wave_sum(float v) {
#pragma unroll
    for (int o = 1; o < 64; o <<= 1) v += __shfl_xor(v, o);
    return v;
}
__device__ __forceinline__ void tr_block(const float* src  , int ldw, bf16* dst  , int K, LAS float* scr, int lane) {
    const int kr = lane >> 3, c4 = lane & 7;
    f32x4 v[8];
#pragma unroll
    for (int i = 0; i < 8; ++i) v[i] = *(const f32x4*)(src + (size_t)(8 * i + kr) * ldw + 4 * c4);
#pragma unroll
    for (int i = 0; i < 8; ++i) { LAS float* d = scr + (8 * i + kr) * 33 + 4 * c4; d[0] = v[i].x; d[1] = v[i].y; d[2] = v[i].z; d[3] = v[i].w; }
    asm volatile("s_waitcnt lgkmcnt(0)" ::: "memory");
    const int c = lane & 7;
#pragma unroll
    for (int j = 0; j < 4; ++j) { const int n = (lane >> 3) + 8 * j; const LAS float* s = scr + (8 * c) * 33 + n;
        v4u o; o.x = pk2(s[0 * 33], s[1 * 33]); o.y = pk2(s[2 * 33], s[3 * 33]); o.z = pk2(s[4 * 33], s[5 * 33]); o.w = pk2(s[6 * 33], s[7 * 33]);
        *(v4u*)(dst + (size_t)n * K + 8 * c) = o; }
    asm volatile("s_waitcnt lgkmcnt(0)" ::: "memory");
}
template <int MAP> __device__ __forceinline__ void tr_seg(const float* W, int ldw, int K, int c0, int ncols, bf16* WT, int row_off, int F, LAS float* scr, int item, int lane) {
    const int nblk = ncols / 32, kb = item / nblk, nb = item % nblk, k0 = 64 * kb, n0 = 32 * nb;
    int drow;
    if (MAP == 0) drow = row_off + n0; else { int c = n0; const int up = c >= F; if (up) c -= F; drow = row_off + 256 * (c / 128) + 128 * up + (c % 128); }
    tr_block(W + (size_t)k0 * ldw + c0 + n0, ldw, WT + (size_t)drow * K + k0, K, scr, lane);
}

#define XB_TMO      128
#define XB_XCNT(j)  (256  + 64 * (j))
#define XB_XSUB(j)  (1280 + 64 * (j))
#define XB_XGEN(j)  (2304 + 64 * (j))
#define XB_TOP      3328
#define XB_TOPGEN   3392
#define XCD_BAR_WORDS 3456
#define XB_SPIN_CAP (1u << 18)

__device__ __forceinline__ unsigned xb_ld(unsigned* p)              { return __hip_atomic_load(p, __ATOMIC_RELAXED, __HIP_MEMORY_SCOPE_AGENT); }
__device__ __forceinline__ unsigned xb_add(unsigned* p, unsigned v) { return __hip_atomic_fetch_add(p, v, __ATOMIC_RELAXED, __HIP_MEMORY_SCOPE_AGENT); }
__device__ __forceinline__ unsigned xb_xcc_id() { return (unsigned)__builtin_amdgcn_s_getreg((3 << 11) | 20) & 0xFu; }
#define XB_SPIN(cond, bar) do { unsigned _sp = 0; while (cond) { __builtin_amdgcn_s_sleep(1); \
    if ((++_sp & 255u) == 0u) { if (xb_ld(&(bar)[XB_TMO])) break; if (_sp > XB_SPIN_CAP) { atomicAdd(&(bar)[XB_TMO], 1u); break; } } } } while (0)

struct XcdBarrier {
    unsigned* bar; unsigned x;
    volatile LAS unsigned* st;
};

__device__ __forceinline__ XcdBarrier xcd_barrier_post(unsigned* bar, volatile LAS unsigned* st) {
    XcdBarrier b; b.bar = bar; b.x = xb_xcc_id(); b.st = st;
    if (threadIdx.x == 0) (void)xb_add(&bar[XB_XCNT(b.x)], 1u);
    return b;
}
__device__ __forceinline__ void xcd_barrier_complete(unsigned* bar, unsigned x, unsigned& nloc, unsigned& nx) {
    const unsigned G = gridDim.x * gridDim.y * gridDim.z;
    unsigned sum, cnt, mine, sp = 0u;
    for (;;) {
        sum = 0u; cnt = 0u; mine = 0u;
#pragma unroll
        for (unsigned j = 0; j < 16; ++j) { const unsigned c = xb_ld(&bar[XB_XCNT(j)]); sum += c; cnt += (c > 0u) ? 1u : 0u; mine = (j == x) ? c : mine; }
        if (sum == G) break;
        __builtin_amdgcn_s_sleep(1);
        if ((++sp & 255u) == 0u) { if (xb_ld(&bar[XB_TMO])) break; if (sp > XB_SPIN_CAP) { atomicAdd(&bar[XB_TMO], 1u); break; } }
    }
    nloc = mine > 0u ? mine : 1u; nx = cnt > 0u ? cnt : 1u;
}

__device__ __forceinline__ void xcd_barrier(const XcdBarrier& b) {
    asm volatile("s_waitcnt vmcnt(0)" ::: "memory");
    __syncthreads();
    if (threadIdx.x == 0) {
        unsigned* bar = b.bar;
        __builtin_amdgcn_s_waitcnt(0);
        unsigned nloc = b.st[0], nx = b.st[1];
        if (nloc == 0u) { xcd_barrier_complete(bar, b.x, nloc, nx); b.st[0] = nloc; b.st[1] = nx; }
        const unsigned old = xb_add(&bar[XB_XSUB(b.x)], 1u);
        const unsigned gen = old / nloc;
        if (old + 1u == (gen + 1u) * nloc) {
            __builtin_amdgcn_fence(__ATOMIC_RELEASE, "agent");
            asm volatile("s_waitcnt vmcnt(0)" ::: "memory");
            const unsigned og = xb_add(&bar[XB_TOP], 1u);
            const unsigned tg = og / nx;
            if (og + 1u == (tg + 1u) * nx) xb_add(&bar[XB_TOPGEN], 1u);
            else XB_SPIN(xb_ld(&bar[XB_TOPGEN]) == tg, bar);
            __builtin_amdgcn_fence(__ATOMIC_ACQUIRE, "agent");
            xb_add(&bar[XB_XGEN(b.x)], 1u);
            asm volatile("s_waitcnt vmcnt(0)" ::: "memory");
        } else {
            XB_SPIN(xb_ld(&bar[XB_XGEN(b.x)]) == gen, bar);
            __builtin_amdgcn_fence(__ATOMIC_ACQUIRE, "agent");
            asm volatile("s_waitcnt vmcnt(0)" ::: "memory");
        }
    }
    __syncthreads();
}

__device__ __forceinline__ unsigned char* launder(unsigned char* p) { asm volatile("" : "+s"(p)); return p; }
struct Args { const float* in[23]; float* out; unsigned char* ws; };

template <int SRC, int EXTRA>
__device__ __forceinline__ void ln_phase(LAS unsigned char* lds, int G, const float* src, const pg8::PrevLN hp, const float* ys, const int* pos, const float* gwt, const int* tailid, const float* part,
                                         const float* g, const float* b, float* of32, float* stats, bf16* obf, const float* w8, int w8ld, const float* bf8, float* logf, int* eidx, float* gwout, unsigned* gcount) {
    int tid = threadIdx.x; asm volatile("" : "+v"(tid)); const int lane = tid & 63, wave = tid >> 6;
    LAS float* w8s = (LAS float*)lds;
    LAS unsigned* lcnt = (LAS unsigned*)(lds + 32768);
    if (EXTRA != 0) { for (int i = tid; i < 8192; i += NT) { const int k = i >> 3, j = i & 7; w8s[j * 1024 + k] = w8[(size_t)k * w8ld + j]; } if (tid < 8) lcnt[tid] = 0u; __syncthreads(); }
    f32x4 gv[4], bv[4];
#pragma unroll
    for (int j = 0; j < 4; ++j) { gv[j] = *(const f32x4*)(g + 256 * j + 4 * lane); bv[j] = *(const f32x4*)(b + 256 * j + 4 * lane); }
    const int gw = blockIdx.x * NWAVES + wave, NGW = G * NWAVES;
    for (int row = gw; row < M; row += NGW) {
        f32x4 v[4];
        if (SRC == 0) {
#pragma unroll
            for (int j = 0; j < 4; ++j) v[j] = *(const f32x4*)(src + (size_t)row * 1024 + 256 * j + 4 * lane);
        } else {
            const int p0 = pos[2 * row], p1 = pos[2 * row + 1]; const float w0 = gwt[2 * row], w1 = gwt[2 * row + 1]; const float hm = hp.stats[2 * row], hr = hp.stats[2 * row + 1];
#pragma unroll
            for (int j = 0; j < 4; ++j) { const f32x4 a = (*(const f32x4*)(hp.src + (size_t)row * 1024 + 256 * j + 4 * lane) - hm) * hr * *(const f32x4*)(hp.g + 256 * j + 4 * lane) + *(const f32x4*)(hp.b + 256 * j + 4 * lane);
                f32x4 y[2];
#pragma unroll
                for (int q = 0; q < 2; ++q) { const int p = q ? p1 : p0; const int t = __builtin_amdgcn_readfirstlane(tailid[(p >> 8) * 4 + j]);
                    if (t < 0) y[q] = *(const f32x4*)(ys + (size_t)p * 1024 + 256 * j + 4 * lane);
                    else { f32x4 acc = (f32x4){0.f, 0.f, 0.f, 0.f};
#pragma unroll
                        for (int sl = 0; sl < 7; ++sl) acc = acc + *(const f32x4*)(part + ((size_t)(t * 7 + sl) * 256 + (p & 255)) * 256 + 4 * lane);
                        y[q] = acc; } }
                v[j] = a * ALPHA + y[0] * w0 + y[1] * w1; }
        }
        float s = 0.f;
#pragma unroll
        for (int j = 0; j < 4; ++j) s += (v[j].x + v[j].y) + (v[j].z + v[j].w);
        const float mean = wave_sum(s) * (1.f / 1024.f); float s2 = 0.f;
#pragma unroll
        for (int j = 0; j < 4; ++j) { v[j] = v[j] - mean; s2 += (v[j].x * v[j].x + v[j].y * v[j].y) + (v[j].z * v[j].z + v[j].w * v[j].w); }
        const float rstd = 1.f / sqrtf(wave_sum(s2) * (1.f / 1024.f) + LN_EPS);
        if (stats && lane == 0) { stats[2 * row] = mean; stats[2 * row + 1] = rstd; }
#pragma unroll
        for (int j = 0; j < 4; ++j) { v[j] = v[j] * rstd * gv[j] + bv[j]; if (of32) *(f32x4*)(of32 + (size_t)row * 1024 + 256 * j + 4 * lane) = v[j];
            if (obf) { v2u o; o.x = pk2(v[j].x, v[j].y); o.y = pk2(v[j].z, v[j].w); *(v2u*)(obf + (size_t)row * 1024 + 256 * j + 4 * lane) = o; } }
        if (EXTRA != 0) {
            float d[8];
#pragma unroll
            for (int e = 0; e < 8; ++e) { float a = 0.f;
#pragma unroll
                for (int j = 0; j < 4; ++j) { const f32x4 w = *(const LAS f32x4*)(w8s + e * 1024 + 256 * j + 4 * lane); a += (v[j].x * w.x + v[j].y * w.y) + (v[j].z * w.z + v[j].w * w.w); }
                d[e] = wave_sum(a); }
            if (EXTRA == 1) {
                float x = d[0];
#pragma unroll
                for (int e = 1; e < 8; ++e) x = (lane == e) ? d[e] : x;
                if (lane < 8) { x += bf8[lane]; const float ls = (x >= 0.f) ? -log1pf(__expf(-x)) : (x - log1pf(__expf(x))); logf[(size_t)lane * M + row] = ls; }
            } else {
                int i0 = 0; float v0 = d[0];
#pragma unroll
                for (int e = 1; e < 8; ++e) if (d[e] > v0) { v0 = d[e]; i0 = e; }
                int i1 = -1; float v1 = -INFINITY;
#pragma unroll
                for (int e = 0; e < 8; ++e) if (e != i0 && d[e] > v1) { v1 = d[e]; i1 = e; }
                if (lane == 0) { const float w0 = 1.f / (1.f + __expf(v1 - v0)); eidx[row] = i0 | (i1 << 8); gwout[2 * row] = w0; gwout[2 * row + 1] = 1.f - w0;
                    atomicAdd((unsigned*)&lcnt[i0], 1u); atomicAdd((unsigned*)&lcnt[i1], 1u); }
            }
        }
    }
    if (EXTRA == 2) { __syncthreads(); if (tid < 8) atomicAdd(gcount + tid, lcnt[tid]); }
}

#define GSYNC_CG() do { if constexpr (SEL < 0) cg::this_grid().sync(); } while (0)
#define GSYNC() do { if constexpr (SEL < 0) { XcdBarrier b_; b_.bar = (unsigned*)(launder(args.ws) + WS_BAR); b_.x = xb_xcc_id(); b_.st = (volatile LAS unsigned*)(ldsp + attn_body::LDS_BYTES); xcd_barrier(b_); } } while (0)
#define PHASE(id) if constexpr (SEL < 0 || SEL == (id))
#ifndef PHM
#define PHM 0xffffffffu
#endif
#ifndef REP_G
#define REP_G 1
#endif
#ifndef REP_A
#define REP_A 1
#endif
#ifndef REP_P
#define REP_P 1
#endif
#define GEMM_PHASE(EpiT, SchedT, gg, SS, EE) do { pg8::gemm_phase<EpiT, SchedT, true, true>(ldsp, gg, SS, EE); if constexpr (REP_G > 1) { pg8::gemm_phase<EpiT, SchedT, true, true>(ldsp, gg, SS, EE); } } while (0)

#define q_ctl ((unsigned*)(launder(args.ws) + WS_CTL))
#define q_logf ((float*)(launder(args.ws) + WS_LOGF))
#define q_cum ((float*)(launder(args.ws) + WS_CUM))
#define q_eidx ((int*)(launder(args.ws) + WS_EIDX))
#define q_gwt ((float*)(launder(args.ws) + WS_GW))
#define q_pos ((int*)(launder(args.ws) + WS_POS))
#define q_tile_e ((int*)(launder(args.ws) + WS_TILEE))
#define q_Win_t ((bf16*)(launder(args.ws) + WS_WIN))
#define q_Wbr_t ((bf16*)(launder(args.ws) + WS_WBR))
#define q_Wo_t ((bf16*)(launder(args.ws) + WS_WO))
#define q_Wgu_t ((bf16*)(launder(args.ws) + WS_WGU))
#define q_Wdn_t ((bf16*)(launder(args.ws) + WS_WDN))
#define q_Wegu_t ((bf16*)(launder(args.ws) + WS_WEGU))
#define q_Wedn_t ((bf16*)(launder(args.ws) + WS_WEDN))
#define q_h ((float*)(launder(args.ws) + WS_H))
#define q_stats ((float*)(launder(args.ws) + WS_STATS))
#define q_hb ((bf16*)(launder(args.ws) + WS_HB))
#define q_proj ((bf16*)(launder(args.ws) + WS_PROJ))
#define q_yatt ((bf16*)(launder(args.ws) + WS_YATT))
#define q_odiff ((bf16*)(launder(args.ws) + WS_ODIFF))
#define q_Tb ((float*)(launder(args.ws) + WS_T))
#define q_merged ((bf16*)(launder(args.ws) + WS_MERGED))
#define q_z ((float*)(launder(args.ws) + WS_Z))
#define q_act ((bf16*)(launder(args.ws) + WS_ACT))
#define q_Xs ((bf16*)(launder(args.ws) + WS_XS))
#define q_acts ((bf16*)(launder(args.ws) + WS_ACTS))
#define q_ys ((float*)(launder(args.ws) + WS_YS))
#define in args.in

__device__ __forceinline__ int tid_fresh() { int t = threadIdx.x; asm volatile("" : "+v"(t)); return t; }
#define FRESH_IDS() const int tid = tid_fresh(), lane = tid & 63, wave = __builtin_amdgcn_readfirstlane(tid >> 6)
template <int l, int SEL> __device__ __forceinline__ void layer_body(const Args& args, LAS unsigned char* ldsp, unsigned char* lds, const int G, const int bx, const int vcu) {
        constexpr int B = 1 + 10 * l;
        PHASE(B + 0) {
        if (bx < 8) {
            FRESH_IDS();
            const float* lf = q_logf + (size_t)bx * M + 32 * tid; float* co = q_cum + (size_t)bx * M + 32 * tid;
            f32x4 v[8]; float run = 0.f;
#pragma unroll
            for (int j = 0; j < 8; ++j) { v[j] = *(const f32x4*)(lf + 4 * j); v[j].x += run; v[j].y += v[j].x; v[j].z += v[j].y; v[j].w += v[j].z; run = v[j].w; }
            float inc = run;
#pragma unroll
            for (int o = 1; o < 64; o <<= 1) { const float t = __shfl_up(inc, o); if (lane >= o) inc += t; }
            LAS float* wt = (LAS float*)ldsp;
            if (lane == 63) wt[wave] = inc;
            __syncthreads();
            float base = inc - run;
            for (int w = 0; w < wave; ++w) base += wt[w];
#pragma unroll
            for (int j = 0; j < 8; ++j) *(f32x4*)(co + 4 * j) = v[j] + base;
            __syncthreads();
        }
        {
            pg8::Gemm g{q_hb, q_Win_t + (size_t)l * NPROJ * 1024, M, NPROJ, 1024}; pg8::StaticOrder S; S.init(M, NPROJ, G, bx);
            pg8::EpiProj E{q_proj, attn_body::C2, q_ctl + 16};
            if (PHM & (1u << 1)) GEMM_PHASE(pg8::EpiProj, pg8::StaticOrder, g, S, E);
#ifdef REP_INPROJ
            GEMM_PHASE(pg8::EpiProj, pg8::StaticOrder, g, S, E);
#endif
        }
        }
        GSYNC();

        PHASE(B + 1) {
            typedef attn_body::bf16 abf;
            const abf* pj = (const abf*)q_proj;
#ifndef NO_ATTN0
            for (int p = vcu; p < 256; p += G) { const int vh = p >> 5, s = p & 31;
                const unsigned* nr = q_ctl + 16; const float qn = sqrtf(__uint_as_float(nr[2 * vh]) + __uint_as_float(nr[2 * vh + 1])), kn = sqrtf(__uint_as_float(nr[16 + 2 * vh]) + __uint_as_float(nr[16 + 2 * vh + 1]));
                const float thr = 2.04f * qn * kn + 40.f;
                for (int half = 0; half < 2; ++half) { const int qb = half ? 63 - s : s;
                    attn_body::attn_unit<0, 8>(qb, pj + (size_t)vh * M * 64, pj + (size_t)(8 + vh) * M * 64, pj + (size_t)(16 + vh) * M * 64, (abf*)q_yatt + vh * 64, q_cum + (size_t)vh * M, nullptr, thr, (char*)lds); } }
#endif
#ifndef NO_ATTN1
            for (int p = 256 + vcu; p < 512; p += G) { const int d = (p >> 5) - 8, s = p & 31, hd = d >> 1, c = d & 1;
                for (int half = 0; half < 2; ++half) { const int qb = half ? 63 - s : s;
                    attn_body::attn_unit_d<8>(qb, pj + (size_t)(24 + d) * M * 64, pj + (size_t)(32 + d) * M * 64, pj + (size_t)5 * 512 * M + (size_t)hd * M * 128, (abf*)q_odiff + (size_t)c * M * 512 + hd * 128, nullptr, in[15] + hd, 0.f, (char*)lds); } }
#endif
            if constexpr (REP_A > 1) {
#ifndef NO_DUP0
            for (int p = vcu; p < 256; p += G) { const int vh = p >> 5, s = p & 31;
                const unsigned* nr = q_ctl + 16; const float qn = sqrtf(__uint_as_float(nr[2 * vh]) + __uint_as_float(nr[2 * vh + 1])), kn = sqrtf(__uint_as_float(nr[16 + 2 * vh]) + __uint_as_float(nr[16 + 2 * vh + 1]));
                const float thr = 2.04f * qn * kn + 40.f;
                for (int half = 0; half < 2; ++half) { const int qb = half ? 63 - s : s;
                    attn_body::attn_unit<0, 8>(qb, pj + (size_t)vh * M * 64, pj + (size_t)(8 + vh) * M * 64, pj + (size_t)(16 + vh) * M * 64, (abf*)q_yatt + vh * 64, q_cum + (size_t)vh * M, nullptr, thr, (char*)lds); } }
#endif
#ifndef NO_DUP1
            for (int p = 256 + vcu; p < 512; p += G) { const int d = (p >> 5) - 8, s = p & 31, hd = d >> 1, c = d & 1;
                for (int half = 0; half < 2; ++half) { const int qb = half ? 63 - s : s;
                    attn_body::attn_unit_d<8>(qb, pj + (size_t)(24 + d) * M * 64, pj + (size_t)(32 + d) * M * 64, pj + (size_t)5 * 512 * M + (size_t)hd * M * 128, (abf*)q_odiff + (size_t)c * M * 512 + hd * 128, nullptr, in[15] + hd, 0.f, (char*)lds); } }
#endif
            }
        }
        GSYNC();

        PHASE(B + 2) {
            FRESH_IDS();
            const float lam_init = 0.8f - 0.6f * expf(-0.3f * (float)l);
            const float a1 = wave_sum(in[5][l * 64 + lane] * in[6][l * 64 + lane]), a2 = wave_sum(in[7][l * 64 + lane] * in[8][l * 64 + lane]);
            const float lam = expf(a1) - expf(a2) + lam_init;
            const float* sg = in[9] + l * 128 + (lane & 15) * 8; float gsc[8];
#pragma unroll
            for (int i = 0; i < 8; ++i) gsc[i] = sg[i] * (1.f - lam_init);
            const int gw = bx * NWAVES + wave, NGW = G * NWAVES;
            for (int row = gw; row < M; row += NGW) {
                const v4u a = *(const v4u*)(q_odiff + (size_t)row * 512 + 8 * lane), b = *(const v4u*)(q_odiff + (size_t)(M + row) * 512 + 8 * lane);
                float o[8]; const unsigned aw[4] = {a.x, a.y, a.z, a.w}, bw[4] = {b.x, b.y, b.z, b.w};
#pragma unroll
                for (int i = 0; i < 4; ++i) { o[2 * i] = pg8::bf_lo(aw[i]) - lam * pg8::bf_lo(bw[i]); o[2 * i + 1] = pg8::bf_hi(aw[i]) - lam * pg8::bf_hi(bw[i]); }
                float ss = 0.f;
#pragma unroll
                for (int i = 0; i < 8; ++i) ss += o[i] * o[i];
                ss += __shfl_xor(ss, 1); ss += __shfl_xor(ss, 2); ss += __shfl_xor(ss, 4); ss += __shfl_xor(ss, 8);
                const float r = 1.f / sqrtf(ss * (1.f / 128.f) + SUBLN_EPS);
                v4u w; w.x = pk2(o[0] * r * gsc[0], o[1] * r * gsc[1]); w.y = pk2(o[2] * r * gsc[2], o[3] * r * gsc[3]); w.z = pk2(o[4] * r * gsc[4], o[5] * r * gsc[5]); w.w = pk2(o[6] * r * gsc[6], o[7] * r * gsc[7]);
                *(v4u*)(q_yatt + (size_t)(M + row) * 512 + 8 * lane) = w;
            }
        }
        GSYNC();

        PHASE(B + 3) {
            pg8::Gemm g{q_yatt, q_Wbr_t + (size_t)l * 2048 * 512, 2 * M, 2048, 512}; pg8::MergeOrder S; S.b.init(M, 1024, G, bx);
            pg8::EpiMerge E{q_proj, q_Tb, q_merged};
            if (PHM & (1u << 2)) GEMM_PHASE(pg8::EpiMerge, pg8::MergeOrder, g, S, E);
        }
        GSYNC();
        PHASE(B + 4) {
            pg8::Gemm g{q_merged, q_Wo_t + (size_t)l * 1024 * 1024, M, 1024, 1024}; pg8::StaticOrder S; S.init(M, 1024, G, bx);
            pg8::EpiResid E{l == 0 ? pg8::PrevLN{in[0], q_stats, in[1], in[2]} : pg8::PrevLN{q_z, q_stats, in[21], in[22]}, q_z, ALPHA};
            if (PHM & (1u << 3)) GEMM_PHASE(pg8::EpiResid, pg8::StaticOrder, g, S, E);
        }
        GSYNC();
        PHASE(B + 5) {
        if constexpr (l == 0) { if (PHM & (1u << 12)) ln_phase<0, 0>(ldsp, G, q_z, pg8::PrevLN{nullptr, nullptr, nullptr, nullptr}, nullptr, nullptr, nullptr, nullptr, nullptr, in[13], in[14], nullptr, q_stats, q_hb, nullptr, 0, nullptr, nullptr, nullptr, nullptr, nullptr); }
        else { if (PHM & (1u << 13)) ln_phase<0, 2>(ldsp, G, q_z, pg8::PrevLN{nullptr, nullptr, nullptr, nullptr}, nullptr, nullptr, nullptr, nullptr, nullptr, in[13] + 1024, in[14] + 1024, nullptr, q_stats, q_hb, in[18], 8, nullptr, nullptr, q_eidx, q_gwt, q_ctl); }
        }
        GSYNC();

        if constexpr (l == 0) {
            PHASE(B + 6) {
                pg8::Gemm g{q_hb, q_Wgu_t, M, 2 * DFF, 1024}; pg8::StaticOrder S; S.init(M, 2 * DFF, G, bx);
                pg8::EpiSwiglu E{q_act, DFF, 1 << 20};
                if (PHM & (1u << 4)) GEMM_PHASE(pg8::EpiSwiglu, pg8::StaticOrder, g, S, E);
            }
            GSYNC();
            PHASE(B + 7) {
                pg8::Gemm g{q_act, q_Wdn_t, M, 1024, DFF}; pg8::StaticOrder S; S.init(M, 1024, G, bx);
                pg8::EpiResid E{pg8::PrevLN{q_z, q_stats, in[13], in[14]}, q_z, ALPHA};
                if (PHM & (1u << 5)) GEMM_PHASE(pg8::EpiResid, pg8::StaticOrder, g, S, E);
            }
            GSYNC();
            PHASE(B + 8) if (PHM & (1u << 14)) ln_phase<0, 1>(ldsp, G, q_z, pg8::PrevLN{nullptr, nullptr, nullptr, nullptr}, nullptr, nullptr, nullptr, nullptr, nullptr, in[21], in[22], nullptr, q_stats, q_hb, in[3] + (size_t)1024 * NIN + 1536, NIN, in[4] + 8, q_logf, nullptr, nullptr, nullptr);
            GSYNC();
        } else {
            PHASE(B + 6) {
                FRESH_IDS();
                LAS int* li = (LAS int*)ldsp;
                if (tid < 8) { li[tid] = 0; li[32 + tid] = (int)q_ctl[tid]; }
                __syncthreads();
                if (tid == 0) { int o = 0; for (int e = 0; e < 8; ++e) { li[16 + e] = o; o += (li[32 + e] + 255) & ~255; } li[24] = o; }
                __syncthreads();
                const int npad_rows = li[24];
                if (bx == 0) { for (int t = tid; t < 240; t += NT) { int e = 0; for (int q = 1; q < 8; ++q) if (t * 256 >= li[16 + q]) e = q; q_tile_e[t] = e; } if (tid == 0) q_tile_e[255] = npad_rows / 256; }
                for (int tb = bx * 64; tb < M; tb += G * 64) {
                    int e = 0, r = 0, tok = 0;
                    if (tid < 128) { tok = tb + (tid >> 1); const int ei = q_eidx[tok]; e = (tid & 1) ? (ei >> 8) & 0xff : ei & 0xff; r = atomicAdd((int*)&li[e], 1); }
                    __syncthreads();
                    if (tid < 8) { li[8 + tid] = (int)atomicAdd(q_ctl + 8 + tid, (unsigned)li[tid]); }
                    __syncthreads();
                    if (tid < 128) { const int p = li[16 + e] + li[8 + e] + r; q_pos[2 * tok + (tid & 1)] = p; ((LAS int*)ldsp)[64 + tid] = p; }
                    __syncthreads();
                    if (tid < 8) li[tid] = 0;
                    for (int sidx = wave; sidx < 128; sidx += NWAVES) { const int p = ((LAS int*)ldsp)[64 + sidx]; const int tk = tb + (sidx >> 1);
#pragma unroll
                        for (int q = 0; q < 2; ++q) *(v4u*)(q_Xs + (size_t)p * 1024 + 512 * q + 8 * lane) = *(const v4u*)(q_hb + (size_t)tk * 1024 + 512 * q + 8 * lane); }
                    __syncthreads();
                }
                if (bx == 0) {
                    const int nMt = npad_rows / 256, nwg = nMt * 4, lim = pg8::main_units(nwg, G); int* tl = q_tile_e + 8192;
                    pg8::i32x4* tm = (pg8::i32x4*)(q_tile_e + 1024); pg8::i32x4* tt = (pg8::i32x4*)(q_tile_e + 4096);
                    for (int t = tid; t < nwg; t += NT) tl[t] = -1;
                    __syncthreads();
                    for (int L = tid; L < nwg; L += NT) { pg8::Unit u; pg8::map_unit(L, nMt, 4, u); int e = 0; for (int q = 1; q < 8; ++q) if (u.pm * 256 >= li[16 + q]) e = q;
                        if (L < lim) tm[L] = (pg8::i32x4){u.pm, u.pn + 4 * e, 0, 0};
                        else { tl[u.pm * 4 + u.pn] = L - lim; for (int sl = 0; sl < pg8::TAIL_KS; ++sl) tt[(L - lim) * pg8::TAIL_KS + sl] = (pg8::i32x4){u.pm, u.pn + 4 * e, sl * pg8::TAIL_K, (L - lim) * pg8::TAIL_KS + sl}; } }
                    if (tid == 0) { q_tile_e[254] = lim; q_tile_e[253] = (nwg - lim) * pg8::TAIL_KS; }
                }
                for (int e = 0; e < 8; ++e) { const int c = li[32 + e], st = li[16 + e] + c, en = li[16 + e] + ((c + 255) & ~255);
                    for (int rr = st + bx * NWAVES + wave; rr < en; rr += G * NWAVES) {
#pragma unroll
                        for (int q = 0; q < 2; ++q) *(v4u*)(q_Xs + (size_t)rr * 1024 + 512 * q + 8 * lane) = (v4u){0u, 0u, 0u, 0u}; } }
            }
            GSYNC();
            PHASE(B + 7) {
                const int mrows = q_tile_e[255] * 256;
                pg8::Gemm g{q_Xs, q_Wegu_t, mrows, 2 * DFFE, 1024}; pg8::MoeOrder S; S.b.init(mrows, 2 * DFFE, G, bx); S.te = q_tile_e; S.nper = 28;
                pg8::EpiSwiglu E{q_acts, DFFE, 28};
                if (PHM & (1u << 6)) GEMM_PHASE(pg8::EpiSwiglu, pg8::MoeOrder, g, S, E);
            }
            GSYNC();
            PHASE(B + 8) {
                const int mrows = q_tile_e[255] * 256, lim = q_tile_e[254], nsub = q_tile_e[253];
                {
                    pg8::Gemm g{q_acts, q_Wedn_t, mrows, 1024, DFFE}; pg8::TableOrder S{(const pg8::i32x4*)(q_tile_e + 1024), lim, G, bx};
                    pg8::EpiStoreF32 E{q_ys, 4};
                    if (PHM & (1u << 7)) GEMM_PHASE(pg8::EpiStoreF32, pg8::TableOrder, g, S, E);
                }
                if (nsub > 0) {
                    pg8::Gemm g{q_acts, q_Wedn_t, mrows, 1024, pg8::TAIL_K, DFFE}; pg8::TableOrder S{(const pg8::i32x4*)(q_tile_e + 4096), nsub, G, bx};
                    pg8::EpiStoreTail E{q_h};
                    GEMM_PHASE(pg8::EpiStoreTail, pg8::TableOrder, g, S, E);
                }
            }
            GSYNC();
            PHASE(B + 9) if (PHM & (1u << 15)) ln_phase<1, 0>(ldsp, G, nullptr, pg8::PrevLN{q_z, q_stats, in[13] + 1024, in[14] + 1024}, q_ys, q_pos, q_gwt, q_tile_e + 8192, q_h, in[21] + 1024, in[22] + 1024, args.out, nullptr, nullptr, nullptr, 0, nullptr, nullptr, nullptr, nullptr, nullptr);
        }
}

template <int SEL> __global__ void __launch_bounds__(NWAVES * 64, 2) fwd_kernel(Args args) {
    extern __shared__ __attribute__((aligned(16))) unsigned char lds[];
    LAS unsigned char* ldsp = (LAS unsigned char*)lds;
    const int G = gridDim.x, bx = blockIdx.x; const int vcu = (G % 8 == 0) ? (bx % 8) * (G / 8) + bx / 8 : bx;
    if constexpr (SEL < 0) { if (threadIdx.x < 2) ((volatile LAS unsigned*)(ldsp + attn_body::LDS_BYTES))[threadIdx.x] = 0u; __syncthreads();
        (void)xcd_barrier_post((unsigned*)(launder(args.ws) + WS_BAR), (volatile LAS unsigned*)(ldsp + attn_body::LDS_BYTES)); }
    PHASE(0) {
        FRESH_IDS();
        LAS float* scr = (LAS float*)(ldsp + wave * 16384);
        const int gw = vcu * NWAVES + wave, NGW = G * NWAVES;
        constexpr int I_A = 16 * 48, I_B = 16 * 112, I_BR = 8 * 32, I_O = 16 * 32, I_L = I_A + I_B + 2 * I_BR + I_O;
        constexpr int I_GU = 16 * 176, I_DN = 44 * 32, I_EGU = 16 * 224, I_EDN = 56 * 32;
        constexpr int NITEMS = 2 * I_L + I_GU + I_DN + 8 * I_EGU + 8 * I_EDN;
        _Pragma("nounroll") for (int repp_ = 0; repp_ < REP_P; ++repp_)
        for (int it = gw; it < NITEMS; it += NGW) {
            int r = it;
            if (r < 2 * I_L) { const int l = r / I_L; r -= l * I_L; const float* win = in[3] + (size_t)l * 1024 * NIN; bf16* wt = q_Win_t + (size_t)l * NPROJ * 1024;
                if (r < I_A) { tr_seg<0>(win, NIN, 1024, 0, 1536, wt, 0, 0, scr, r, lane); continue; } r -= I_A;
                if (r < I_B) { tr_seg<0>(win, NIN, 1024, 1544, 3584, wt, 1536, 0, scr, r, lane); continue; } r -= I_B;
                if (r < I_BR) { tr_seg<0>(in[10] + (size_t)l * 512 * 1024, 1024, 512, 0, 1024, q_Wbr_t + (size_t)l * 2048 * 512, 0, 0, scr, r, lane); continue; } r -= I_BR;
                if (r < I_BR) { tr_seg<0>(in[11] + (size_t)l * 512 * 1024, 1024, 512, 0, 1024, q_Wbr_t + (size_t)l * 2048 * 512, 1024, 0, scr, r, lane); continue; } r -= I_BR;
                tr_seg<0>(in[12] + (size_t)l * 1024 * 1024, 1024, 1024, 0, 1024, q_Wo_t + (size_t)l * 1024 * 1024, 0, 0, scr, r, lane); continue; }
            r -= 2 * I_L;
            if (r < I_GU) { tr_seg<1>(in[16], 2 * DFF, 1024, 0, 2 * DFF, q_Wgu_t, 0, DFF, scr, r, lane); continue; } r -= I_GU;
            if (r < I_DN) { tr_seg<0>(in[17], 1024, DFF, 0, 1024, q_Wdn_t, 0, 0, scr, r, lane); continue; } r -= I_DN;
            if (r < 8 * I_EGU) { const int e = r / I_EGU; r -= e * I_EGU; tr_seg<1>(in[19] + (size_t)e * 1024 * 2 * DFFE, 2 * DFFE, 1024, 0, 2 * DFFE, q_Wegu_t + (size_t)e * 2 * DFFE * 1024, 0, DFFE, scr, r, lane); continue; } r -= 8 * I_EGU;
            { const int e = r / I_EDN; r -= e * I_EDN; tr_seg<0>(in[20] + (size_t)e * DFFE * 1024, 1024, DFFE, 0, 1024, q_Wedn_t + (size_t)e * 1024 * DFFE, 0, 0, scr, r, lane); }
        }
        __syncthreads();
        if (PHM & (1u << 11)) ln_phase<0, 1>(ldsp, G, in[0], pg8::PrevLN{nullptr, nullptr, nullptr, nullptr}, nullptr, nullptr, nullptr, nullptr, nullptr, in[1], in[2], nullptr, q_stats, q_hb, in[3] + 1536, NIN, in[4], q_logf, nullptr, nullptr, nullptr);
    }
    GSYNC_CG();

    layer_body<0, SEL>(args, ldsp, lds, G, bx, vcu);
    layer_body<1, SEL>(args, ldsp, lds, G, bx, vcu);
}

#undef q_ctl
#undef q_logf
#undef q_cum
#undef q_eidx
#undef q_gwt
#undef q_pos
#undef q_tile_e
#undef q_Win_t
#undef q_Wbr_t
#undef q_Wo_t
#undef q_Wgu_t
#undef q_Wdn_t
#undef q_Wegu_t
#undef q_Wedn_t
#undef q_h
#undef q_stats
#undef q_hb
#undef q_proj
#undef q_yatt
#undef q_odiff
#undef q_Tb
#undef q_merged
#undef q_z
#undef q_act
#undef q_Xs
#undef q_acts
#undef q_ys
#undef in
#ifndef N_LAUNCH_MODE
#define N_LAUNCH_MODE 0
#endif
template <int S> static void launch_sel(int grid, Args& a, hipStream_t stream) {
    static bool attr = false;
    if (!attr) { (void)hipFuncSetAttribute((const void*)fwd_kernel<S>, hipFuncAttributeMaxDynamicSharedMemorySize, LDS_BYTES); attr = true; }
    hipLaunchKernelGGL(fwd_kernel<S>, dim3(grid), dim3(NWAVES * 64), LDS_BYTES, stream, a);
}
template <int S> static void launch_all(int grid, Args& a, hipStream_t stream) {
    if constexpr (S <= 20) { if constexpr (S != 10) launch_sel<S>(grid, a, stream); launch_all<S + 1>(grid, a, stream); }
}
extern "C" void kernel_launch(void* const* d_in, const int* in_sizes, int n_in, void* d_out, int out_size, void* d_ws, size_t ws_size, hipStream_t stream) {
    static int grid = 0;
    if (grid == 0) {
        if (n_in != 23 || out_size != M * DMODEL || ws_size < WS_END) { fprintf(stderr, "kernel_launch: unexpected shapes (n_in %d, out %d, ws %zu)\n", n_in, out_size, ws_size); grid = -1; return; }
        int dev = 0, cus = 0;
        (void)hipGetDevice(&dev); (void)hipDeviceGetAttribute(&cus, hipDeviceAttributeMultiprocessorCount, dev);
#if N_LAUNCH_MODE == 0
        int per_cu = 0;
        if (hipFuncSetAttribute((const void*)fwd_kernel<-1>, hipFuncAttributeMaxDynamicSharedMemorySize, LDS_BYTES) != hipSuccess) { fprintf(stderr, "kernel_launch: hipFuncSetAttribute failed\n"); grid = -1; return; }
        if (hipOccupancyMaxActiveBlocksPerMultiprocessor(&per_cu, (const void*)fwd_kernel<-1>, NWAVES * 64, LDS_BYTES) != hipSuccess || per_cu < 1) { fprintf(stderr, "kernel_launch: occupancy query says %d\n", per_cu); }
        (void)hipGetLastError();
#endif
        grid = cus;
    }
    if (grid < 0) return;
    (void)hipMemsetAsync((char*)d_ws + WS_CTL, 0, 32768, stream);
    Args a{};
    for (int i = 0; i < 23; ++i) a.in[i] = (const float*)d_in[i];
    a.out = (float*)d_out; a.ws = (unsigned char*)d_ws;
#if N_LAUNCH_MODE == 0
    void* kargs[] = {&a};
    hipError_t e = hipLaunchCooperativeKernel((const void*)fwd_kernel<-1>, dim3(grid), dim3(NWAVES * 64), kargs, LDS_BYTES, stream);
    if (e != hipSuccess) fprintf(stderr, "cooperative launch failed: %s (grid %d)\n", hipGetErrorString(e), grid);
#else
    launch_all<0>(grid, a, stream);
#endif
}
```

Before: 2.981 ms.

## Run MoE expert GEMMs in FP8 with scaled MFMA and tidy thread-id plumbing

Expert gate-up and down weights are now quantised to FP8 with a fixed scale. Routed activations and the SwiGLU output are also stored as FP8, and both expert GEMMs use the 16x16x128 f8f6f4 scaled MFMA with rescaling in the epilogues. This halves the memory and LDS traffic of the MoE channel mixer and raises matrix throughput. The tail split-K chunk shrinks, attention K/V DMA switches to buffer loads with scalar offsets, and thread and lane ids are recomputed via mbcnt and readfirstlane to cut register pressure. FP8 with fixed scales risks accuracy loss on outliers.

```diff
diff --git a/kernel.hip b/kernel.hip
--- a/kernel.hip
+++ b/kernel.hip
@@ -5,6 +5,9 @@
 #include <cstdint>
 #include <cmath>
 namespace cg = cooperative_groups;
+__device__ __forceinline__ int lane_now() { int l; asm volatile("v_mbcnt_lo_u32_b32 %0, -1, 0\n\tv_mbcnt_hi_u32_b32 %0, -1, %0" : "=v"(l)); return l; }
+__device__ __forceinline__ int mk_tid(int wv) { return (wv << 6) | lane_now(); }
+__device__ __forceinline__ float shx(float v, int o) { const int l = lane_now(); return __int_as_float(__builtin_amdgcn_ds_bpermute((l ^ o) << 2, __float_as_int(v))); }
 namespace pg8 {
 #define PG8_LAS __attribute__((address_space(3)))
 typedef unsigned short bf16_t;
@@ -69,9 +72,9 @@
 #pragma unroll
                     for (int bj = 0; bj < 2; ++bj) { const f32x4 v0 = acc[ai][bj][m][0] * sc, v1 = acc[ai][bj][m][1] * sc;
                         float ss = (v0[0] * v0[0] + v0[1] * v0[1]) + (v0[2] * v0[2] + v0[3] * v0[3]) + (v1[0] * v1[0] + v1[1] * v1[1]) + (v1[2] * v1[2] + v1[3] * v1[3]);
-                        ss += __shfl_xor(ss, 16); ss += __shfl_xor(ss, 32); mx[bj] = fmaxf(mx[bj], ss); }
-#pragma unroll
-            for (int bj = 0; bj < 2; ++bj) { float v = mx[bj]; v = fmaxf(v, __shfl_xor(v, 1)); v = fmaxf(v, __shfl_xor(v, 2)); v = fmaxf(v, __shfl_xor(v, 4)); v = fmaxf(v, __shfl_xor(v, 8));
+                        ss += shx(ss, 16); ss += shx(ss, 32); mx[bj] = fmaxf(mx[bj], ss); }
+#pragma unroll
+            for (int bj = 0; bj < 2; ++bj) { float v = mx[bj]; v = fmaxf(v, shx(v, 1)); v = fmaxf(v, shx(v, 2)); v = fmaxf(v, shx(v, 4)); v = fmaxf(v, shx(v, 8));
                 if (fr == 0 && fq == 0) atomicMax(nrm + (pn >> 1) * 16 + (4 * (pn & 1) + 2 * bj + (wc >> 1)) * 2 + (wc & 1), __float_as_uint(v)); }
         }
     }
@@ -133,9 +136,26 @@
                 *(u32x4*)(O + (size_t)(row0 + ai * HALF + m * 16) * ldo + col0) = w; }
     }
 };
+struct EpiSwiglu8 {
+    static constexpr bool PERM = true, AFTER_DRAIN = false;
+    unsigned char* O; int ldo; int nper; float isc, osc;
+    __device__ __forceinline__ void operator()(const f32x4 (&acc)[2][2][4][2], const Unit& u, int wr, int wc, int fr, int fq) const {
+        const int pnl = u.pn % nper; const int row0 = u.pm * BM + wr * 64 + fr, col0 = pnl * HALF + wc * 32 + 8 * fq;
+#pragma unroll
+        for (int ai = 0; ai < 2; ++ai)
+#pragma unroll
+            for (int m = 0; m < 4; ++m) { const f32x4 g0 = acc[ai][0][m][0] * isc, g1 = acc[ai][0][m][1] * isc, u0 = acc[ai][1][m][0] * isc, u1 = acc[ai][1][m][1] * isc; float r[8];
+#pragma unroll
+                for (int i = 0; i < 4; ++i) { r[i] = g0[i] * sigm(g0[i]) * u0[i] * osc; r[4 + i] = g1[i] * sigm(g1[i]) * u1[i] * osc; }
+                int w0 = 0, w1 = 0; w0 = __builtin_amdgcn_cvt_pk_fp8_f32(r[0], r[1], w0, false); w0 = __builtin_amdgcn_cvt_pk_fp8_f32(r[2], r[3], w0, true);
+                w1 = __builtin_amdgcn_cvt_pk_fp8_f32(r[4], r[5], w1, false); w1 = __builtin_amdgcn_cvt_pk_fp8_f32(r[6], r[7], w1, true);
+                typedef unsigned u32x2 __attribute__((ext_vector_type(2)));
+                *(u32x2*)(O + (size_t)(row0 + ai * HALF + m * 16) * ldo + col0) = (u32x2){(unsigned)w0, (unsigned)w1}; }
+    }
+};
 struct EpiStoreF32 {
     static constexpr bool PERM = false, AFTER_DRAIN = false;
-    float* O; int nper;
+    float* O; int nper; float sc;
     __device__ __forceinline__ void operator()(const f32x4 (&acc)[2][2][4][2], const Unit& u, int wr, int wc, int fr, int fq) const {
         const int pnl = u.pn % nper; const int row0 = u.pm * BM + wr * 64 + fr, col0 = pnl * BM + wc * 32 + 4 * fq;
 #pragma unroll
@@ -145,7 +165,7 @@
 #pragma unroll
                 for (int bj = 0; bj < 2; ++bj)
 #pragma unroll
-                    for (int n = 0; n < 2; ++n) *(f32x4*)(O + ro + bj * HALF + n * 16) = acc[ai][bj][m][n]; }
+                    for (int n = 0; n < 2; ++n) *(f32x4*)(O + ro + bj * HALF + n * 16) = acc[ai][bj][m][n] * sc; }
     }
 };
 __device__ __forceinline__ void map_unit(int L, int nM, int nN, Unit& u) {
@@ -154,17 +174,17 @@
     u.pm = fm + ((wgid % nig) % gsz); u.pn = (wgid % nig) / gsz;
 }
 __device__ __forceinline__ int main_units(int nwg, int G) { const int full = (nwg / G) * G, r = nwg - full; return (r > 0 && r <= G / 8 && full > 0) ? full : nwg; }
-constexpr int TAIL_KS = 7, TAIL_K = 512;
+constexpr int TAIL_KS = 7, TAIL_K = 256;
 typedef int i32x4 __attribute__((ext_vector_type(4)));
 struct TableOrder {
     const i32x4* t; int n, G, c;
-    __device__ bool next(int i, Unit& u) const { const int j = i * G + c; if (j >= n) return false; const i32x4 e = t[j]; u.pm = e.x; u.pn = e.y; u.koff = e.z; u.aux = e.w; return true; }
+    __device__ bool next(int i, Unit& u) const { const int j = i * G + c; if (j >= n) return false; const i32x4 e = t[j]; u.pm = __builtin_amdgcn_readfirstlane(e.x); u.pn = __builtin_amdgcn_readfirstlane(e.y); u.koff = __builtin_amdgcn_readfirstlane(e.z); u.aux = __builtin_amdgcn_readfirstlane(e.w); return true; }
     __device__ __forceinline__ void a_ready(const Unit&) const {}
     __device__ __forceinline__ void done(const Unit&) const {}
 };
 struct EpiStoreTail {
     static constexpr bool PERM = false, AFTER_DRAIN = false;
-    float* part;
+    float* part; float sc;
     __device__ __forceinline__ void operator()(const f32x4 (&acc)[2][2][4][2], const Unit& u, int wr, int wc, int fr, int fq) const {
         float* base = part + (size_t)u.aux * 65536;
         int row0 = wr * 64 + fr, col0 = wc * 32 + 4 * fq; asm volatile("" : "+v"(row0), "+v"(col0));
@@ -175,7 +195,7 @@
 #pragma unroll
                 for (int bj = 0; bj < 2; ++bj)
 #pragma unroll
-                    for (int n = 0; n < 2; ++n) *(f32x4*)(base + ro + bj * HALF + n * 16) = acc[ai][bj][m][n]; }
+                    for (int n = 0; n < 2; ++n) *(f32x4*)(base + ro + bj * HALF + n * 16) = acc[ai][bj][m][n] * sc; }
     }
 };
 struct MergeOrder {
@@ -186,14 +206,16 @@
 };
 struct MoeOrder {
     StaticOrder b; const int* te; int nper;
-    __device__ bool next(int i, Unit& u) const { if (!b.next(i, u)) return false; u.pn += te[u.pm] * nper; return true; }
+    __device__ bool next(int i, Unit& u) const { if (!b.next(i, u)) return false; u.pn += __builtin_amdgcn_readfirstlane(te[u.pm]) * nper; return true; }
     __device__ __forceinline__ void a_ready(const Unit&) const {}
     __device__ __forceinline__ void done(const Unit&) const {}
 };
 
-template <class Epi, class Sched, bool ALIGN_EPI = false, bool SP2 = false>
-__device__ __forceinline__ void gemm_phase(PG8_LAS unsigned char* lds, const Gemm g, const Sched& S, const Epi& E) {
-    int tid = threadIdx.x; asm volatile("" : "+v"(tid)); const int wid = __builtin_amdgcn_readfirstlane(tid >> 6), lane = tid & 63, wr = wid >> 2, wc = wid & 3, fr = lane & 15, fq = lane >> 4;
+typedef int i32x4v __attribute__((ext_vector_type(4)));
+typedef int i32x8v __attribute__((ext_vector_type(8)));
+template <class Epi, class Sched, bool ALIGN_EPI = false, bool SP2 = false, bool F8 = false>
+__device__ __forceinline__ void gemm_phase(PG8_LAS unsigned char* lds, const Gemm g, const Sched& S, const Epi& E, const int wv) {
+    const int tid = ::mk_tid(wv); const int wid = wv, lane = tid & 63, wr = wid >> 2, wc = wid & 3, fr = lane & 15, fq = lane >> 4;
     const int K = g.K, nt = K / BK, LD = g.ld ? g.ld : g.K;
     unsigned voffA[2], voffB[2];
 #pragma unroll
@@ -210,10 +232,13 @@
     const __amdgpu_buffer_rsrc_t rs_voffB = __builtin_amdgcn_make_buffer_rsrc((void*)g.Bt, 0, 0x7fffffff, 0x00020000);
 #define PG8_STAGE(bufoff, gbase, voff) do { _Pragma("unroll") for (int _i = 0; _i < 2; ++_i) \
         __builtin_amdgcn_raw_ptr_buffer_load_lds(rs_##voff, (PG8_LAS unsigned*)(lds + (bufoff) + ldsw + _i * 8192), 16, (int)(voff)[_i], (int)(gbase), 0, 0); } while (0)
-#define PG8_LDA(dst, b, h) do { _Pragma("unroll") for (int m = 0; m < 4; ++m) _Pragma("unroll") for (int k = 0; k < 2; ++k) dst[m][k] = *(const PG8_LAS bf16x8*)(lds + PG8_SA(b, h) + aoff + m * 2048 + k * 1024); } while (0)
-#define PG8_LDB(dst, b, h) do { _Pragma("unroll") for (int n = 0; n < 2; ++n) _Pragma("unroll") for (int k = 0; k < 2; ++k) dst[n][k] = *(const PG8_LAS bf16x8*)(lds + PG8_SB(b, h) + boff + n * 2048 + k * 1024); } while (0)
-#define PG8_MMA(ai, bj, At, Bt) do { __builtin_amdgcn_s_setprio(1); _Pragma("unroll") for (int m = 0; m < 4; ++m) _Pragma("unroll") for (int n = 0; n < 2; ++n) _Pragma("unroll") for (int k = 0; k < 2; ++k) \
-        acc[ai][bj][m][n] = __builtin_amdgcn_mfma_f32_16x16x32_bf16(Bt[n][k], At[m][k], acc[ai][bj][m][n], 0, 0, 0); __builtin_amdgcn_s_setprio(0); } while (0)
+#define PG8_LDA(dst, b, h) do { if constexpr (F8) { _Pragma("unroll") for (int m = 0; m < 4; ++m) dst##8[m] = __builtin_shufflevector(*(const PG8_LAS i32x4v*)(lds + PG8_SA(b, h) + aoff + m * 2048), *(const PG8_LAS i32x4v*)(lds + PG8_SA(b, h) + aoff + m * 2048 + 1024), 0, 1, 2, 3, 4, 5, 6, 7); } \
+        else { _Pragma("unroll") for (int m = 0; m < 4; ++m) _Pragma("unroll") for (int k = 0; k < 2; ++k) dst[m][k] = *(const PG8_LAS bf16x8*)(lds + PG8_SA(b, h) + aoff + m * 2048 + k * 1024); } } while (0)
+#define PG8_LDB(dst, b, h) do { if constexpr (F8) { _Pragma("unroll") for (int n = 0; n < 2; ++n) dst##8[n] = __builtin_shufflevector(*(const PG8_LAS i32x4v*)(lds + PG8_SB(b, h) + boff + n * 2048), *(const PG8_LAS i32x4v*)(lds + PG8_SB(b, h) + boff + n * 2048 + 1024), 0, 1, 2, 3, 4, 5, 6, 7); } \
+        else { _Pragma("unroll") for (int n = 0; n < 2; ++n) _Pragma("unroll") for (int k = 0; k < 2; ++k) dst[n][k] = *(const PG8_LAS bf16x8*)(lds + PG8_SB(b, h) + boff + n * 2048 + k * 1024); } } while (0)
+#define PG8_MMA(ai, bj, At, Bt) do { __builtin_amdgcn_s_setprio(1); _Pragma("unroll") for (int m = 0; m < 4; ++m) _Pragma("unroll") for (int n = 0; n < 2; ++n) { \
+        if constexpr (F8) { acc[ai][bj][m][n] = __builtin_amdgcn_mfma_scale_f32_16x16x128_f8f6f4(Bt##8[n], At##8[m], acc[ai][bj][m][n], 0, 0, 0, 0, 0, 0); } \
+        else { _Pragma("unroll") for (int k = 0; k < 2; ++k) acc[ai][bj][m][n] = __builtin_amdgcn_mfma_f32_16x16x32_bf16(Bt[n][k], At[m][k], acc[ai][bj][m][n], 0, 0, 0); } } __builtin_amdgcn_s_setprio(0); } while (0)
 #define PG8_WAIT_V(n) asm volatile("s_waitcnt vmcnt(" #n ")" ::: "memory")
 #define PG8_WAIT_L(n) asm volatile("s_waitcnt lgkmcnt(" #n ")" ::: "memory")
 #define PG8_BAR __builtin_amdgcn_s_barrier()
@@ -230,6 +255,7 @@
 #pragma unroll
                 for (int n = 0; n < 2; ++n) acc[a][b][m][n] = (f32x4){0.f, 0.f, 0.f, 0.f};
     bf16x8 At[4][2], B0[2][2], B1[2][2];
+    i32x8v At8[4], B08[2], B18[2];
     unsigned cA = (unsigned)cur.pm * tstep + (unsigned)cur.koff * 2u, cB = (unsigned)cur.pn * tstep + (unsigned)cur.koff * 2u;
     S.a_ready(cur);
     if constexpr (SP2) {
@@ -245,9 +271,11 @@
         PG8_STAGE(PG8_SB(1, 0), cB + kstep, voffB); PG8_STAGE(PG8_SA(1, 0), cA + kstep, voffA); PG8_STAGE(PG8_SB(1, 1), cB + hstep + kstep, voffB);
         PG8_WAIT_V(6); PG8_BAR;
     }
+    _Pragma("clang loop unroll(disable)")
     for (;;) {
         const bool has_next = S.next(ui + 1, nxt);
         const unsigned nA = has_next ? (unsigned)nxt.pm * tstep + (unsigned)nxt.koff * 2u : cA, nB = has_next ? (unsigned)nxt.pn * tstep + (unsigned)nxt.koff * 2u : cB;
+        _Pragma("clang loop unroll(disable)")
         for (int t = 0; t < nt; t += 2) {
             const bool last = (t == nt - 2);
             const unsigned a1 = cA + (unsigned)(t + 1) * kstep;
@@ -283,7 +311,8 @@
             }
         }
         if constexpr (ALIGN_EPI) { if (wr == 0) PG8_BAR; }
-        if constexpr (!Epi::AFTER_DRAIN) { E(acc, cur, wr, wc, fr, fq); S.done(cur); }
+        if constexpr (!Epi::AFTER_DRAIN) { const int t2_ = ::mk_tid(wv); const int l2_ = t2_ & 63;
+            E(acc, cur, wr, wc, l2_ & 15, l2_ >> 4); S.done(cur); }
         if (!has_next) break;
 #pragma unroll
         for (int a = 0; a < 2; ++a)
@@ -355,6 +384,10 @@
 constexpr float C2=0.125f*1.4426950408889634f;
 __device__ __forceinline__ void glds16(const void*gsrc,unsigned lds_dst){unsigned keep;
   asm volatile("s_mov_b32 %0, m0\n\ts_mov_b32 m0, %2\n\ts_nop 0\n\tglobal_load_lds_dwordx4 %1, off\n\ts_mov_b32 m0, %0":"=&s"(keep):"v"(gsrc),"s"(lds_dst):"memory");}
+typedef int rsrc4 __attribute__((ext_vector_type(4)));
+__device__ __forceinline__ rsrc4 mk_rsrc(const void*p){ const unsigned long long a=(unsigned long long)(uintptr_t)p; rsrc4 r; r.x=(int)(unsigned)a; r.y=(int)((unsigned)(a>>32)&0xffffu); r.z=0x7fffffff; r.w=0x00020000; return r; }
+__device__ __forceinline__ void bglds16(rsrc4 rs,unsigned voff,unsigned soff,unsigned lds_dst){unsigned keep;
+  asm volatile("s_mov_b32 %0, m0\n\ts_mov_b32 m0, %2\n\ts_nop 0\n\tbuffer_load_dwordx4 %1, %3, %4 offen lds\n\ts_mov_b32 m0, %0":"=&s"(keep):"v"(voff),"s"(lds_dst),"s"(rs),"s"(soff):"memory");}
 __device__ __forceinline__ float max3f(float a,float b,float c){float r;asm("v_max3_f32 %0, %1, %2, %3":"=v"(r):"v"(a),"v"(b),"v"(c));return r;}
 __device__ __forceinline__ float max2f(float a,float b){float r;asm("v_max_f32_e32 %0, %1, %2":"=v"(r):"v"(a),"v"(b));return r;}
 __device__ __forceinline__ float fadd_s(float a,float b){float r;asm("v_add_f32_e32 %0, %1, %2":"=v"(r):"v"(a),"v"(b));return r;}
@@ -410,8 +443,8 @@
 #ifndef ATTN_STORE16
 #define ATTN_STORE16(p,v) (*(u32x4*)(p)=(v))
 #endif
-template<int MODE,int THRL> __device__ __forceinline__ void attn_unit(int qb,const bf16*Q,const bf16*__restrict__ K,const bf16*__restrict__ V,bf16*O,const float*__restrict__ cum,const float*__restrict__ relb,const float thr,char*shm){
-  int tid=threadIdx.x; asm volatile("":"+v"(tid)); const int lane=tid&63,r32=lane&31,hi=lane>>5; const int wid=__builtin_amdgcn_readfirstlane(tid>>6);
+template<int MODE,int THRL> __device__ __forceinline__ void attn_unit(int qb,const bf16*Q,const bf16*__restrict__ K,const bf16*__restrict__ V,bf16*O,const float*__restrict__ cum,const float*__restrict__ relb,const float thr,char*shm,const int wv){
+  const int tid=::mk_tid(wv); const int lane=tid&63,r32=lane&31,hi=lane>>5; const int wid=wv;
   const int q0=qb*QB;
   const bf16*Qw=Q+(long)(q0+wid*QBLK)*PITCH;
   typedef __attribute__((address_space(3))) float* lds_fptr;
@@ -569,8 +602,8 @@
   #undef RESC
   #undef ROT
 }
-template<int THRL> __device__ __forceinline__ void attn_unit_d(int qb,const bf16*Q,const bf16*__restrict__ K,const bf16*__restrict__ V,bf16*O,const float*__restrict__ cum,const float*__restrict__ relb,const float thr,char*shm){
-  int tid=threadIdx.x; asm volatile("":"+v"(tid)); const int lane=tid&63,r32=lane&31,hi=lane>>5; const int wid=__builtin_amdgcn_readfirstlane(tid>>6);
+template<int THRL> __device__ __forceinline__ void attn_unit_d(int qb,const bf16*Q,const bf16*__restrict__ K,const bf16*__restrict__ V,bf16*O,const float*__restrict__ cum,const float*__restrict__ relb,const float thr,char*shm,const int wv){
+  const int tid=::mk_tid(wv); const int lane=tid&63,r32=lane&31,hi=lane>>5; const int wid=wv;
   constexpr int MODE=1; constexpr int VSLOT=16384; constexpr int LDS_WS=LDS_V+NSLOT*VSLOT, LDS_OST=LDS_WS+NW*64*4, LDS_KB=LDS_OST+NW*4096; static_assert(LDS_KB+512<=LDS_BYTES,"lds");
   const int q0=qb*QB;
   const bf16*Qw=Q+(long)(q0+wid*QBLK)*PITCH;
@@ -591,12 +624,12 @@
   const unsigned lds0=(unsigned)(uintptr_t)shm;
   float*wsf=(float*)(shm+LDS_WS)+wid*64;
   const bf16*Kh=K+(long)tskip*KVBLK*PITCH,*Vh=V+(long)tskip*KVBLK*PITCH; const lds_fptr kbt=kb3+64*tskip;
-  const bf16*ksrc=Kh+(long)lane*PITCH+wid*8;
+  const rsrc4 rK=mk_rsrc(Kh), rV=mk_rsrc(Vh); const unsigned kvo=(unsigned)(lane*PITCH+wid*8)*2u;
   constexpr int VPITCH=128;
-  const bf16*vsrc=Vh+(long)(16*(wid&3)+(lane>>2))*VPITCH+(wid>>2)*32+(lane&3)*8;
+  const unsigned vvo=(unsigned)((16*(wid&3)+(lane>>2))*VPITCH+(wid>>2)*32+(lane&3)*8)*2u;
   const unsigned kdst=lds0+LDS_K+wid*1024, vdst=lds0+LDS_V+wid*1024;
-  #define DMA_K(t,slot) glds16(ksrc+(long)(t)*KVBLK*PITCH,(unsigned)__builtin_amdgcn_readfirstlane(kdst+(slot)))
-  #define DMA_V(t,slot) do{ glds16(vsrc+(long)(t)*KVBLK*VPITCH,(unsigned)__builtin_amdgcn_readfirstlane(vdst+(slot))); glds16(vsrc+64+(long)(t)*KVBLK*VPITCH,(unsigned)__builtin_amdgcn_readfirstlane(vdst+8192+(slot))); }while(0)
+  #define DMA_K(t,slot) bglds16(rK,kvo,(unsigned)__builtin_amdgcn_readfirstlane((t)*(KVBLK*PITCH*2)),(unsigned)__builtin_amdgcn_readfirstlane(kdst+(slot)))
+  #define DMA_V(t,slot) do{ bglds16(rV,vvo,(unsigned)__builtin_amdgcn_readfirstlane((t)*(KVBLK*VPITCH*2)),(unsigned)__builtin_amdgcn_readfirstlane(vdst+(slot))); bglds16(rV,vvo,(unsigned)__builtin_amdgcn_readfirstlane((t)*(KVBLK*VPITCH*2)+128),(unsigned)__builtin_amdgcn_readfirstlane(vdst+8192+(slot))); }while(0)
   const int vb0=(int)(lds0+LDS_V)+((lane>>4)&1)*32+(lane&3)*8+(4*hi+((lane&15)>>2))*64;
   const char*Kbase=shm+LDS_K; bf16x8 kf[8];
   const lds_cptr shm3=(lds_cptr)shm; const lds_cptr kp0=shm3+LDS_K+hi*1024+r32*16; const lds_cptr vp0=shm3+LDS_V+((lane>>4)&1)*32+(lane&3)*8+(4*hi+((lane&15)>>2))*64;
@@ -764,6 +797,7 @@
 constexpr size_t WS_H = 229 * MiB, WS_HB = 293 * MiB;
 constexpr size_t WS_PROJ = 325 * MiB, WS_YATT = 485 * MiB, WS_ODIFF = 517 * MiB, WS_T = 549 * MiB, WS_MERGED = 613 * MiB, WS_Z = 645 * MiB, WS_ACT = 709 * MiB;
 constexpr size_t WS_XS = 325 * MiB, WS_ACTS = 393 * MiB, WS_YS = 709 * MiB, WS_END = 845 * MiB;
+constexpr float W8_SCALE = 64.f, A8_SCALE = 16.f;
 constexpr int MAXP = 2 * M + NEXP * 256;
 static_assert(WS_XS + (size_t)MAXP * 1024 * 2 <= WS_ACTS && WS_ACTS + (size_t)MAXP * DFFE * 2 <= WS_Z && WS_YS + (size_t)MAXP * 1024 * 4 <= WS_END, "moe overlay");
 static_assert(WS_PROJ + (size_t)M * NPROJ * 2 <= WS_YATT && WS_ACT + (size_t)M * DFF * 2 <= WS_END, "ws map");
@@ -774,7 +808,7 @@
 __device__ __forceinline__ unsigned pk2(float lo, float hi) { return f2bf(lo) | (f2bf(hi) << 16); }
 __device__ __forceinline__ float wave_sum(float v) {
 #pragma unroll
-    for (int o = 1; o < 64; o <<= 1) v += __shfl_xor(v, o);
+    for (int o = 1; o < 64; o <<= 1) v += shx(v, o);
     return v;
 }
 __device__ __forceinline__ void tr_block(const float* src  , int ldw, bf16* dst  , int K, LAS float* scr, int lane) {
@@ -791,6 +825,28 @@
         v4u o; o.x = pk2(s[0 * 33], s[1 * 33]); o.y = pk2(s[2 * 33], s[3 * 33]); o.z = pk2(s[4 * 33], s[5 * 33]); o.w = pk2(s[6 * 33], s[7 * 33]);
         *(v4u*)(dst + (size_t)n * K + 8 * c) = o; }
     asm volatile("s_waitcnt lgkmcnt(0)" ::: "memory");
+}
+__device__ __forceinline__ void tr_block8(const float* src, int ldw, unsigned char* dst  , int Kb, float sc, LAS float* scr, int lane) {
+    const int kr = lane >> 3, c4 = lane & 7;
+    f32x4 v[8];
+#pragma unroll
+    for (int i = 0; i < 8; ++i) v[i] = *(const f32x4*)(src + (size_t)(8 * i + kr) * ldw + 4 * c4);
+#pragma unroll
+    for (int i = 0; i < 8; ++i) { LAS float* d = scr + (8 * i + kr) * 33 + 4 * c4; d[0] = v[i].x; d[1] = v[i].y; d[2] = v[i].z; d[3] = v[i].w; }
+    asm volatile("s_waitcnt lgkmcnt(0)" ::: "memory");
+    const int c = lane & 7;
+#pragma unroll
+    for (int j = 0; j < 4; ++j) { const int n = (lane >> 3) + 8 * j; const LAS float* s = scr + (8 * c) * 33 + n;
+        int w0 = 0, w1 = 0; w0 = __builtin_amdgcn_cvt_pk_fp8_f32(s[0 * 33] * sc, s[1 * 33] * sc, w0, false); w0 = __builtin_amdgcn_cvt_pk_fp8_f32(s[2 * 33] * sc, s[3 * 33] * sc, w0, true);
+        w1 = __builtin_amdgcn_cvt_pk_fp8_f32(s[4 * 33] * sc, s[5 * 33] * sc, w1, false); w1 = __builtin_amdgcn_cvt_pk_fp8_f32(s[6 * 33] * sc, s[7 * 33] * sc, w1, true);
+        *(v2u*)(dst + (size_t)n * Kb + 8 * c) = (v2u){(unsigned)w0, (unsigned)w1}; }
+    asm volatile("s_waitcnt lgkmcnt(0)" ::: "memory");
+}
+template <int MAP> __device__ __forceinline__ void tr_seg8(const float* W, int ldw, int K, int c0, int ncols, unsigned char* WT, int row_off, int F, float sc, LAS float* scr, int item, int lane) {
+    const int nblk = ncols / 32, kb = item / nblk, nb = item % nblk, k0 = 64 * kb, n0 = 32 * nb;
+    int drow;
+    if (MAP == 0) drow = row_off + n0; else { int c = n0; const int up = c >= F; if (up) c -= F; drow = row_off + 256 * (c / 128) + 128 * up + (c % 128); }
+    tr_block8(W + (size_t)k0 * ldw + c0 + n0, ldw, WT + (size_t)drow * K + k0, K, sc, scr, lane);
 }
 template <int MAP> __device__ __forceinline__ void tr_seg(const float* W, int ldw, int K, int c0, int ncols, bf16* WT, int row_off, int F, LAS float* scr, int item, int lane) {
     const int nblk = ncols / 32, kb = item / nblk, nb = item % nblk, k0 = 64 * kb, n0 = 32 * nb;
@@ -819,9 +875,9 @@
     volatile LAS unsigned* st;
 };
 
-__device__ __forceinline__ XcdBarrier xcd_barrier_post(unsigned* bar, volatile LAS unsigned* st) {
+__device__ __forceinline__ XcdBarrier xcd_barrier_post(unsigned* bar, volatile LAS unsigned* st, const int wv) {
     XcdBarrier b; b.bar = bar; b.x = xb_xcc_id(); b.st = st;
-    if (threadIdx.x == 0) (void)xb_add(&bar[XB_XCNT(b.x)], 1u);
+    if (mk_tid(wv) == 0) (void)xb_add(&bar[XB_XCNT(b.x)], 1u);
     return b;
 }
 __device__ __forceinline__ void xcd_barrier_complete(unsigned* bar, unsigned x, unsigned& nloc, unsigned& nx) {
@@ -838,10 +894,10 @@
     nloc = mine > 0u ? mine : 1u; nx = cnt > 0u ? cnt : 1u;
 }
 
-__device__ __forceinline__ void xcd_barrier(const XcdBarrier& b) {
+__device__ __forceinline__ void xcd_barrier(const XcdBarrier& b, const int wv) {
     asm volatile("s_waitcnt vmcnt(0)" ::: "memory");
     __syncthreads();
-    if (threadIdx.x == 0) {
+    if (mk_tid(wv) == 0) {
         unsigned* bar = b.bar;
         __builtin_amdgcn_s_waitcnt(0);
         unsigned nloc = b.st[0], nx = b.st[1];
@@ -868,12 +924,17 @@
 }
 
 __device__ __forceinline__ unsigned char* launder(unsigned char* p) { asm volatile("" : "+s"(p)); return p; }
+typedef const __attribute__((address_space(4))) unsigned char* karg_ptr;
+__device__ __forceinline__ karg_ptr karg_base() { karg_ptr p = (karg_ptr)__builtin_amdgcn_kernarg_segment_ptr(); asm volatile("" : "+s"(p)); return p; }
+struct KArgIn { __device__ __forceinline__ const float* operator[](int k) const { return *(const float* const __attribute__((address_space(4)))*)(karg_base() + 8 * k); } };
+__device__ __forceinline__ float* karg_out() { return *(float* const __attribute__((address_space(4)))*)(karg_base() + 184); }
+__device__ __forceinline__ unsigned char* karg_ws() { return *(unsigned char* const __attribute__((address_space(4)))*)(karg_base() + 192); }
 struct Args { const float* in[23]; float* out; unsigned char* ws; };
 
 template <int SRC, int EXTRA>
 __device__ __forceinline__ void ln_phase(LAS unsigned char* lds, int G, const float* src, const pg8::PrevLN hp, const float* ys, const int* pos, const float* gwt, const int* tailid, const float* part,
-                                         const float* g, const float* b, float* of32, float* stats, bf16* obf, const float* w8, int w8ld, const float* bf8, float* logf, int* eidx, float* gwout, unsigned* gcount) {
-    int tid = threadIdx.x; asm volatile("" : "+v"(tid)); const int lane = tid & 63, wave = tid >> 6;
+                                         const float* g, const float* b, float* of32, float* stats, bf16* obf, const float* w8, int w8ld, const float* bf8, float* logf, int* eidx, float* gwout, unsigned* gcount, const int wv) {
+    const int tid = mk_tid(wv); const int lane = tid & 63, wave = wv;
     LAS float* w8s = (LAS float*)lds;
     LAS unsigned* lcnt = (LAS unsigned*)(lds + 32768);
     if (EXTRA != 0) { for (int i = tid; i < 8192; i += NT) { const int k = i >> 3, j = i & 7; w8s[j * 1024 + k] = w8[(size_t)k * w8ld + j]; } if (tid < 8) lcnt[tid] = 0u; __syncthreads(); }
@@ -939,7 +1000,7 @@
 }
 
 #define GSYNC_CG() do { if constexpr (SEL < 0) cg::this_grid().sync(); } while (0)
-#define GSYNC() do { if constexpr (SEL < 0) { XcdBarrier b_; b_.bar = (unsigned*)(launder(args.ws) + WS_BAR); b_.x = xb_xcc_id(); b_.st = (volatile LAS unsigned*)(ldsp + attn_body::LDS_BYTES); xcd_barrier(b_); } } while (0)
+#define GSYNC() do { if constexpr (SEL < 0) { XcdBarrier b_; b_.bar = (unsigned*)(karg_ws() + WS_BAR); b_.x = xb_xcc_id(); b_.st = (volatile LAS unsigned*)(ldsp + attn_body::LDS_BYTES); xcd_barrier(b_, wv); } } while (0)
 #define PHASE(id) if constexpr (SEL < 0 || SEL == (id))
 #ifndef PHM
 #define PHM 0xffffffffu
@@ -953,40 +1014,41 @@
 #ifndef REP_P
 #define REP_P 1
 #endif
-#define GEMM_PHASE(EpiT, SchedT, gg, SS, EE) do { pg8::gemm_phase<EpiT, SchedT, true, true>(ldsp, gg, SS, EE); if constexpr (REP_G > 1) { pg8::gemm_phase<EpiT, SchedT, true, true>(ldsp, gg, SS, EE); } } while (0)
-
-#define q_ctl ((unsigned*)(launder(args.ws) + WS_CTL))
-#define q_logf ((float*)(launder(args.ws) + WS_LOGF))
-#define q_cum ((float*)(launder(args.ws) + WS_CUM))
-#define q_eidx ((int*)(launder(args.ws) + WS_EIDX))
-#define q_gwt ((float*)(launder(args.ws) + WS_GW))
-#define q_pos ((int*)(launder(args.ws) + WS_POS))
-#define q_tile_e ((int*)(launder(args.ws) + WS_TILEE))
-#define q_Win_t ((bf16*)(launder(args.ws) + WS_WIN))
-#define q_Wbr_t ((bf16*)(launder(args.ws) + WS_WBR))
-#define q_Wo_t ((bf16*)(launder(args.ws) + WS_WO))
-#define q_Wgu_t ((bf16*)(launder(args.ws) + WS_WGU))
-#define q_Wdn_t ((bf16*)(launder(args.ws) + WS_WDN))
-#define q_Wegu_t ((bf16*)(launder(args.ws) + WS_WEGU))
-#define q_Wedn_t ((bf16*)(launder(args.ws) + WS_WEDN))
-#define q_h ((float*)(launder(args.ws) + WS_H))
-#define q_stats ((float*)(launder(args.ws) + WS_STATS))
-#define q_hb ((bf16*)(launder(args.ws) + WS_HB))
-#define q_proj ((bf16*)(launder(args.ws) + WS_PROJ))
-#define q_yatt ((bf16*)(launder(args.ws) + WS_YATT))
-#define q_odiff ((bf16*)(launder(args.ws) + WS_ODIFF))
-#define q_Tb ((float*)(launder(args.ws) + WS_T))
-#define q_merged ((bf16*)(launder(args.ws) + WS_MERGED))
-#define q_z ((float*)(launder(args.ws) + WS_Z))
-#define q_act ((bf16*)(launder(args.ws) + WS_ACT))
-#define q_Xs ((bf16*)(launder(args.ws) + WS_XS))
-#define q_acts ((bf16*)(launder(args.ws) + WS_ACTS))
-#define q_ys ((float*)(launder(args.ws) + WS_YS))
-#define in args.in
-
-__device__ __forceinline__ int tid_fresh() { int t = threadIdx.x; asm volatile("" : "+v"(t)); return t; }
-#define FRESH_IDS() const int tid = tid_fresh(), lane = tid & 63, wave = __builtin_amdgcn_readfirstlane(tid >> 6)
-template <int l, int SEL> __device__ __forceinline__ void layer_body(const Args& args, LAS unsigned char* ldsp, unsigned char* lds, const int G, const int bx, const int vcu) {
+#define GEMM_PHASE8(EpiT, SchedT, gg, SS, EE) pg8::gemm_phase<EpiT, SchedT, true, true, true>(ldsp, gg, SS, EE, wv)
+#define GEMM_PHASE(EpiT, SchedT, gg, SS, EE) do { pg8::gemm_phase<EpiT, SchedT, true, true>(ldsp, gg, SS, EE, wv); if constexpr (REP_G > 1) { pg8::gemm_phase<EpiT, SchedT, true, true>(ldsp, gg, SS, EE, wv); } } while (0)
+
+#define q_ctl ((unsigned*)(karg_ws() + WS_CTL))
+#define q_logf ((float*)(karg_ws() + WS_LOGF))
+#define q_cum ((float*)(karg_ws() + WS_CUM))
+#define q_eidx ((int*)(karg_ws() + WS_EIDX))
+#define q_gwt ((float*)(karg_ws() + WS_GW))
+#define q_pos ((int*)(karg_ws() + WS_POS))
+#define q_tile_e ((int*)(karg_ws() + WS_TILEE))
+#define q_Win_t ((bf16*)(karg_ws() + WS_WIN))
+#define q_Wbr_t ((bf16*)(karg_ws() + WS_WBR))
+#define q_Wo_t ((bf16*)(karg_ws() + WS_WO))
+#define q_Wgu_t ((bf16*)(karg_ws() + WS_WGU))
+#define q_Wdn_t ((bf16*)(karg_ws() + WS_WDN))
+#define q_Wegu_t ((bf16*)(karg_ws() + WS_WEGU))
+#define q_Wedn_t ((bf16*)(karg_ws() + WS_WEDN))
+#define q_h ((float*)(karg_ws() + WS_H))
+#define q_stats ((float*)(karg_ws() + WS_STATS))
+#define q_hb ((bf16*)(karg_ws() + WS_HB))
+#define q_proj ((bf16*)(karg_ws() + WS_PROJ))
+#define q_yatt ((bf16*)(karg_ws() + WS_YATT))
+#define q_odiff ((bf16*)(karg_ws() + WS_ODIFF))
+#define q_Tb ((float*)(karg_ws() + WS_T))
+#define q_merged ((bf16*)(karg_ws() + WS_MERGED))
+#define q_z ((float*)(karg_ws() + WS_Z))
+#define q_act ((bf16*)(karg_ws() + WS_ACT))
+#define q_Xs ((bf16*)(karg_ws() + WS_XS))
+#define q_acts ((bf16*)(karg_ws() + WS_ACTS))
+#define q_ys ((float*)(karg_ws() + WS_YS))
+#define in KArgIn()
+
+__device__ __forceinline__ int tid_fresh(int wv) { return mk_tid(wv); }
+#define FRESH_IDS() const int tid = tid_fresh(wv), lane = tid & 63, wave = wv
+template <int l, int SEL> __device__ __forceinline__ void layer_body(const Args& args, LAS unsigned char* ldsp, unsigned char* lds, const int G, const int bx, const int vcu, const int wv) {
         constexpr int B = 1 + 10 * l;
         PHASE(B + 0) {
         if (bx < 8) {
@@ -1026,12 +1088,12 @@
                 const unsigned* nr = q_ctl + 16; const float qn = sqrtf(__uint_as_float(nr[2 * vh]) + __uint_as_float(nr[2 * vh + 1])), kn = sqrtf(__uint_as_float(nr[16 + 2 * vh]) + __uint_as_float(nr[16 + 2 * vh + 1]));
                 const float thr = 2.04f * qn * kn + 40.f;
                 for (int half = 0; half < 2; ++half) { const int qb = half ? 63 - s : s;
-                    attn_body::attn_unit<0, 8>(qb, pj + (size_t)vh * M * 64, pj + (size_t)(8 + vh) * M * 64, pj + (size_t)(16 + vh) * M * 64, (abf*)q_yatt + vh * 64, q_cum + (size_t)vh * M, nullptr, thr, (char*)lds); } }
+                    attn_body::attn_unit<0, 8>(qb, pj + (size_t)vh * M * 64, pj + (size_t)(8 + vh) * M * 64, pj + (size_t)(16 + vh) * M * 64, (abf*)q_yatt + vh * 64, q_cum + (size_t)vh * M, nullptr, thr, (char*)lds, wv); } }
 #endif
 #ifndef NO_ATTN1
             for (int p = 256 + vcu; p < 512; p += G) { const int d = (p >> 5) - 8, s = p & 31, hd = d >> 1, c = d & 1;
                 for (int half = 0; half < 2; ++half) { const int qb = half ? 63 - s : s;
-                    attn_body::attn_unit_d<8>(qb, pj + (size_t)(24 + d) * M * 64, pj + (size_t)(32 + d) * M * 64, pj + (size_t)5 * 512 * M + (size_t)hd * M * 128, (abf*)q_odiff + (size_t)c * M * 512 + hd * 128, nullptr, in[15] + hd, 0.f, (char*)lds); } }
+                    attn_body::attn_unit_d<8>(qb, pj + (size_t)(24 + d) * M * 64, pj + (size_t)(32 + d) * M * 64, pj + (size_t)5 * 512 * M + (size_t)hd * M * 128, (abf*)q_odiff + (size_t)c * M * 512 + hd * 128, nullptr, in[15] + hd, 0.f, (char*)lds, wv); } }
 #endif
             if constexpr (REP_A > 1) {
 #ifndef NO_DUP0
@@ -1039,12 +1101,12 @@
                 const unsigned* nr = q_ctl + 16; const float qn = sqrtf(__uint_as_float(nr[2 * vh]) + __uint_as_float(nr[2 * vh + 1])), kn = sqrtf(__uint_as_float(nr[16 + 2 * vh]) + __uint_as_float(nr[16 + 2 * vh + 1]));
                 const float thr = 2.04f * qn * kn + 40.f;
                 for (int half = 0; half < 2; ++half) { const int qb = half ? 63 - s : s;
-                    attn_body::attn_unit<0, 8>(qb, pj + (size_t)vh * M * 64, pj + (size_t)(8 + vh) * M * 64, pj + (size_t)(16 + vh) * M * 64, (abf*)q_yatt + vh * 64, q_cum + (size_t)vh * M, nullptr, thr, (char*)lds); } }
+                    attn_body::attn_unit<0, 8>(qb, pj + (size_t)vh * M * 64, pj + (size_t)(8 + vh) * M * 64, pj + (size_t)(16 + vh) * M * 64, (abf*)q_yatt + vh * 64, q_cum + (size_t)vh * M, nullptr, thr, (char*)lds, wv); } }
 #endif
 #ifndef NO_DUP1
             for (int p = 256 + vcu; p < 512; p += G) { const int d = (p >> 5) - 8, s = p & 31, hd = d >> 1, c = d & 1;
                 for (int half = 0; half < 2; ++half) { const int qb = half ? 63 - s : s;
-                    attn_body::attn_unit_d<8>(qb, pj + (size_t)(24 + d) * M * 64, pj + (size_t)(32 + d) * M * 64, pj + (size_t)5 * 512 * M + (size_t)hd * M * 128, (abf*)q_odiff + (size_t)c * M * 512 + hd * 128, nullptr, in[15] + hd, 0.f, (char*)lds); } }
+                    attn_body::attn_unit_d<8>(qb, pj + (size_t)(24 + d) * M * 64, pj + (size_t)(32 + d) * M * 64, pj + (size_t)5 * 512 * M + (size_t)hd * M * 128, (abf*)q_odiff + (size_t)c * M * 512 + hd * 128, nullptr, in[15] + hd, 0.f, (char*)lds, wv); } }
 #endif
             }
         }
@@ -1067,7 +1129,7 @@
                 float ss = 0.f;
 #pragma unroll
                 for (int i = 0; i < 8; ++i) ss += o[i] * o[i];
-                ss += __shfl_xor(ss, 1); ss += __shfl_xor(ss, 2); ss += __shfl_xor(ss, 4); ss += __shfl_xor(ss, 8);
+                ss += shx(ss, 1); ss += shx(ss, 2); ss += shx(ss, 4); ss += shx(ss, 8);
                 const float r = 1.f / sqrtf(ss * (1.f / 128.f) + SUBLN_EPS);
                 v4u w; w.x = pk2(o[0] * r * gsc[0], o[1] * r * gsc[1]); w.y = pk2(o[2] * r * gsc[2], o[3] * r * gsc[3]); w.z = pk2(o[4] * r * gsc[4], o[5] * r * gsc[5]); w.w = pk2(o[6] * r * gsc[6], o[7] * r * gsc[7]);
                 *(v4u*)(q_yatt + (size_t)(M + row) * 512 + 8 * lane) = w;
@@ -1088,8 +1150,8 @@
         }
         GSYNC();
         PHASE(B + 5) {
-        if constexpr (l == 0) { if (PHM & (1u << 12)) ln_phase<0, 0>(ldsp, G, q_z, pg8::PrevLN{nullptr, nullptr, nullptr, nullptr}, nullptr, nullptr, nullptr, nullptr, nullptr, in[13], in[14], nullptr, q_stats, q_hb, nullptr, 0, nullptr, nullptr, nullptr, nullptr, nullptr); }
-        else { if (PHM & (1u << 13)) ln_phase<0, 2>(ldsp, G, q_z, pg8::PrevLN{nullptr, nullptr, nullptr, nullptr}, nullptr, nullptr, nullptr, nullptr, nullptr, in[13] + 1024, in[14] + 1024, nullptr, q_stats, q_hb, in[18], 8, nullptr, nullptr, q_eidx, q_gwt, q_ctl); }
+        if constexpr (l == 0) { if (PHM & (1u << 12)) ln_phase<0, 0>(ldsp, G, q_z, pg8::PrevLN{nullptr, nullptr, nullptr, nullptr}, nullptr, nullptr, nullptr, nullptr, nullptr, in[13], in[14], nullptr, q_stats, q_hb, nullptr, 0, nullptr, nullptr, nullptr, nullptr, nullptr, wv); }
+        else { if (PHM & (1u << 13)) ln_phase<0, 2>(ldsp, G, q_z, pg8::PrevLN{nullptr, nullptr, nullptr, nullptr}, nullptr, nullptr, nullptr, nullptr, nullptr, in[13] + 1024, in[14] + 1024, nullptr, q_stats, q_hb, in[18], 8, nullptr, nullptr, q_eidx, q_gwt, q_ctl, wv); }
         }
         GSYNC();
 
@@ -1106,7 +1168,7 @@
                 if (PHM & (1u << 5)) GEMM_PHASE(pg8::EpiResid, pg8::StaticOrder, g, S, E);
             }
             GSYNC();
-            PHASE(B + 8) if (PHM & (1u << 14)) ln_phase<0, 1>(ldsp, G, q_z, pg8::PrevLN{nullptr, nullptr, nullptr, nullptr}, nullptr, nullptr, nullptr, nullptr, nullptr, in[21], in[22], nullptr, q_stats, q_hb, in[3] + (size_t)1024 * NIN + 1536, NIN, in[4] + 8, q_logf, nullptr, nullptr, nullptr);
+            PHASE(B + 8) if (PHM & (1u << 14)) ln_phase<0, 1>(ldsp, G, q_z, pg8::PrevLN{nullptr, nullptr, nullptr, nullptr}, nullptr, nullptr, nullptr, nullptr, nullptr, in[21], in[22], nullptr, q_stats, q_hb, in[3] + (size_t)1024 * NIN + 1536, NIN, in[4] + 8, q_logf, nullptr, nullptr, nullptr, wv);
             GSYNC();
         } else {
             PHASE(B + 6) {
@@ -1128,8 +1190,12 @@
                     __syncthreads();
                     if (tid < 8) li[tid] = 0;
                     for (int sidx = wave; sidx < 128; sidx += NWAVES) { const int p = ((LAS int*)ldsp)[64 + sidx]; const int tk = tb + (sidx >> 1);
-#pragma unroll
-                        for (int q = 0; q < 2; ++q) *(v4u*)(q_Xs + (size_t)p * 1024 + 512 * q + 8 * lane) = *(const v4u*)(q_hb + (size_t)tk * 1024 + 512 * q + 8 * lane); }
+                        { const v4u a = *(const v4u*)(q_hb + (size_t)tk * 1024 + 16 * lane), b = *(const v4u*)(q_hb + (size_t)tk * 1024 + 16 * lane + 8); v4u o; int w;
+                            w = 0; w = __builtin_amdgcn_cvt_pk_fp8_f32(pg8::bf_lo(a.x), pg8::bf_hi(a.x), w, false); w = __builtin_amdgcn_cvt_pk_fp8_f32(pg8::bf_lo(a.y), pg8::bf_hi(a.y), w, true); o.x = (unsigned)w;
+                            w = 0; w = __builtin_amdgcn_cvt_pk_fp8_f32(pg8::bf_lo(a.z), pg8::bf_hi(a.z), w, false); w = __builtin_amdgcn_cvt_pk_fp8_f32(pg8::bf_lo(a.w), pg8::bf_hi(a.w), w, true); o.y = (unsigned)w;
+                            w = 0; w = __builtin_amdgcn_cvt_pk_fp8_f32(pg8::bf_lo(b.x), pg8::bf_hi(b.x), w, false); w = __builtin_amdgcn_cvt_pk_fp8_f32(pg8::bf_lo(b.y), pg8::bf_hi(b.y), w, true); o.z = (unsigned)w;
+                            w = 0; w = __builtin_amdgcn_cvt_pk_fp8_f32(pg8::bf_lo(b.z), pg8::bf_hi(b.z), w, false); w = __builtin_amdgcn_cvt_pk_fp8_f32(pg8::bf_lo(b.w), pg8::bf_hi(b.w), w, true); o.w = (unsigned)w;
+                            *(v4u*)((unsigned char*)q_Xs + (size_t)p * 1024 + 16 * lane) = o; } }
                     __syncthreads();
                 }
                 if (bx == 0) {
@@ -1144,32 +1210,31 @@
                 }
                 for (int e = 0; e < 8; ++e) { const int c = li[32 + e], st = li[16 + e] + c, en = li[16 + e] + ((c + 255) & ~255);
                     for (int rr = st + bx * NWAVES + wave; rr < en; rr += G * NWAVES) {
-#pragma unroll
-                        for (int q = 0; q < 2; ++q) *(v4u*)(q_Xs + (size_t)rr * 1024 + 512 * q + 8 * lane) = (v4u){0u, 0u, 0u, 0u}; } }
+                        *(v4u*)((unsigned char*)q_Xs + (size_t)rr * 1024 + 16 * lane) = (v4u){0u, 0u, 0u, 0u}; } }
             }
             GSYNC();
             PHASE(B + 7) {
-                const int mrows = q_tile_e[255] * 256;
-                pg8::Gemm g{q_Xs, q_Wegu_t, mrows, 2 * DFFE, 1024}; pg8::MoeOrder S; S.b.init(mrows, 2 * DFFE, G, bx); S.te = q_tile_e; S.nper = 28;
-                pg8::EpiSwiglu E{q_acts, DFFE, 28};
-                if (PHM & (1u << 6)) GEMM_PHASE(pg8::EpiSwiglu, pg8::MoeOrder, g, S, E);
+                const int mrows = __builtin_amdgcn_readfirstlane(q_tile_e[255]) * 256;
+                pg8::Gemm g{q_Xs, q_Wegu_t, mrows, 2 * DFFE, 512}; pg8::MoeOrder S; S.b.init(mrows, 2 * DFFE, G, bx); S.te = q_tile_e; S.nper = 28;
+                pg8::EpiSwiglu8 E{(unsigned char*)q_acts, DFFE, 28, 1.f / W8_SCALE, A8_SCALE};
+                if (PHM & (1u << 6)) GEMM_PHASE8(pg8::EpiSwiglu8, pg8::MoeOrder, g, S, E);
             }
             GSYNC();
             PHASE(B + 8) {
-                const int mrows = q_tile_e[255] * 256, lim = q_tile_e[254], nsub = q_tile_e[253];
+                const int mrows = __builtin_amdgcn_readfirstlane(q_tile_e[255]) * 256, lim = __builtin_amdgcn_readfirstlane(q_tile_e[254]), nsub = __builtin_amdgcn_readfirstlane(q_tile_e[253]);
                 {
-                    pg8::Gemm g{q_acts, q_Wedn_t, mrows, 1024, DFFE}; pg8::TableOrder S{(const pg8::i32x4*)(q_tile_e + 1024), lim, G, bx};
-                    pg8::EpiStoreF32 E{q_ys, 4};
-                    if (PHM & (1u << 7)) GEMM_PHASE(pg8::EpiStoreF32, pg8::TableOrder, g, S, E);
+                    pg8::Gemm g{q_acts, q_Wedn_t, mrows, 1024, DFFE / 2}; pg8::TableOrder S{(const pg8::i32x4*)(q_tile_e + 1024), lim, G, bx};
+                    pg8::EpiStoreF32 E{q_ys, 4, 1.f / (W8_SCALE * A8_SCALE)};
+                    if (PHM & (1u << 7)) GEMM_PHASE8(pg8::EpiStoreF32, pg8::TableOrder, g, S, E);
                 }
                 if (nsub > 0) {
-                    pg8::Gemm g{q_acts, q_Wedn_t, mrows, 1024, pg8::TAIL_K, DFFE}; pg8::TableOrder S{(const pg8::i32x4*)(q_tile_e + 4096), nsub, G, bx};
-                    pg8::EpiStoreTail E{q_h};
-                    GEMM_PHASE(pg8::EpiStoreTail, pg8::TableOrder, g, S, E);
+                    pg8::Gemm g{q_acts, q_Wedn_t, mrows, 1024, pg8::TAIL_K, DFFE / 2}; pg8::TableOrder S{(const pg8::i32x4*)(q_tile_e + 4096), nsub, G, bx};
+                    pg8::EpiStoreTail E{q_h, 1.f / (W8_SCALE * A8_SCALE)};
+                    GEMM_PHASE8(pg8::EpiStoreTail, pg8::TableOrder, g, S, E);
                 }
             }
             GSYNC();
-            PHASE(B + 9) if (PHM & (1u << 15)) ln_phase<1, 0>(ldsp, G, nullptr, pg8::PrevLN{q_z, q_stats, in[13] + 1024, in[14] + 1024}, q_ys, q_pos, q_gwt, q_tile_e + 8192, q_h, in[21] + 1024, in[22] + 1024, args.out, nullptr, nullptr, nullptr, 0, nullptr, nullptr, nullptr, nullptr, nullptr);
+            PHASE(B + 9) if (PHM & (1u << 15)) ln_phase<1, 0>(ldsp, G, nullptr, pg8::PrevLN{q_z, q_stats, in[13] + 1024, in[14] + 1024}, q_ys, q_pos, q_gwt, q_tile_e + 8192, q_h, in[21] + 1024, in[22] + 1024, karg_out(), nullptr, nullptr, nullptr, 0, nullptr, nullptr, nullptr, nullptr, nullptr, wv);
         }
 }
 
@@ -1177,8 +1242,9 @@
     extern __shared__ __attribute__((aligned(16))) unsigned char lds[];
     LAS unsigned char* ldsp = (LAS unsigned char*)lds;
     const int G = gridDim.x, bx = blockIdx.x; const int vcu = (G % 8 == 0) ? (bx % 8) * (G / 8) + bx / 8 : bx;
-    if constexpr (SEL < 0) { if (threadIdx.x < 2) ((volatile LAS unsigned*)(ldsp + attn_body::LDS_BYTES))[threadIdx.x] = 0u; __syncthreads();
-        (void)xcd_barrier_post((unsigned*)(launder(args.ws) + WS_BAR), (volatile LAS unsigned*)(ldsp + attn_body::LDS_BYTES)); }
+    const int wv = __builtin_amdgcn_readfirstlane((int)threadIdx.x >> 6);
+    if constexpr (SEL < 0) { const int t0_ = mk_tid(wv); if (t0_ < 2) ((volatile LAS unsigned*)(ldsp + attn_body::LDS_BYTES))[t0_] = 0u; __syncthreads();
+        (void)xcd_barrier_post((unsigned*)(karg_ws() + WS_BAR), (volatile LAS unsigned*)(ldsp + attn_body::LDS_BYTES), wv); }
     PHASE(0) {
         FRESH_IDS();
         LAS float* scr = (LAS float*)(ldsp + wave * 16384);
@@ -1198,16 +1264,16 @@
             r -= 2 * I_L;
             if (r < I_GU) { tr_seg<1>(in[16], 2 * DFF, 1024, 0, 2 * DFF, q_Wgu_t, 0, DFF, scr, r, lane); continue; } r -= I_GU;
             if (r < I_DN) { tr_seg<0>(in[17], 1024, DFF, 0, 1024, q_Wdn_t, 0, 0, scr, r, lane); continue; } r -= I_DN;
-            if (r < 8 * I_EGU) { const int e = r / I_EGU; r -= e * I_EGU; tr_seg<1>(in[19] + (size_t)e * 1024 * 2 * DFFE, 2 * DFFE, 1024, 0, 2 * DFFE, q_Wegu_t + (size_t)e * 2 * DFFE * 1024, 0, DFFE, scr, r, lane); continue; } r -= 8 * I_EGU;
-            { const int e = r / I_EDN; r -= e * I_EDN; tr_seg<0>(in[20] + (size_t)e * DFFE * 1024, 1024, DFFE, 0, 1024, q_Wedn_t + (size_t)e * 1024 * DFFE, 0, 0, scr, r, lane); }
+            if (r < 8 * I_EGU) { const int e = r / I_EGU; r -= e * I_EGU; tr_seg8<1>(in[19] + (size_t)e * 1024 * 2 * DFFE, 2 * DFFE, 1024, 0, 2 * DFFE, (unsigned char*)q_Wegu_t + (size_t)e * 2 * DFFE * 1024, 0, DFFE, W8_SCALE, scr, r, lane); continue; } r -= 8 * I_EGU;
+            { const int e = r / I_EDN; r -= e * I_EDN; tr_seg8<0>(in[20] + (size_t)e * DFFE * 1024, 1024, DFFE, 0, 1024, (unsigned char*)q_Wedn_t + (size_t)e * 1024 * DFFE, 0, 0, W8_SCALE, scr, r, lane); }
         }
         __syncthreads();
-        if (PHM & (1u << 11)) ln_phase<0, 1>(ldsp, G, in[0], pg8::PrevLN{nullptr, nullptr, nullptr, nullptr}, nullptr, nullptr, nullptr, nullptr, nullptr, in[1], in[2], nullptr, q_stats, q_hb, in[3] + 1536, NIN, in[4], q_logf, nullptr, nullptr, nullptr);
+        if (PHM & (1u << 11)) ln_phase<0, 1>(ldsp, G, in[0], pg8::PrevLN{nullptr, nullptr, nullptr, nullptr}, nullptr, nullptr, nullptr, nullptr, nullptr, in[1], in[2], nullptr, q_stats, q_hb, in[3] + 1536, NIN, in[4], q_logf, nullptr, nullptr, nullptr, wv);
     }
     GSYNC_CG();
 
-    layer_body<0, SEL>(args, ldsp, lds, G, bx, vcu);
-    layer_body<1, SEL>(args, ldsp, lds, G, bx, vcu);
+    layer_body<0, SEL>(args, ldsp, lds, G, bx, vcu, wv);
+    layer_body<1, SEL>(args, ldsp, lds, G, bx, vcu, wv);
 }
 
 #undef q_ctl
```

Result: faster. 2.619 ms (-12.2%).
